# Performance work log

Hardware: AMD Instinct MI355X
Metric: run time of the kernel (lower is better)

The kernel has to match this reference:

```python
"""One inference step of a 4-layer YOCO-style hybrid decoder trunk: two multi-scale pooling layers, then two sliding-window GQA layers with attention sinks that share one K/V.

Per layer i:
  h += mixer_i(rmsnorm(h))
  h += convffn_i(rmsnorm(h))
  h += sigmoid(rmsnorm(h) @ Wg_i) * (p[i] @ Wp_i)
Layers 0..N_A-1 use the causal multi-scale pooling mixer. Layers N_A.. use sliding-window
(128) grouped-query attention with per-head sinks, QK-norm and a T5 relative bias table
shared by all layers. The attention reads one shared K/V computed once from the residual
stream at the end of layer N_A-1.

Inputs:
  x_prompt (BATCH, SEQ, D_MODEL), x_sample (DEC_BATCH, DEC_SEQ, D_MODEL)
  p_prompt (DEPTH, BATCH, SEQ, 256), p_sample (DEPTH, DEC_BATCH, DEC_SEQ, 256)
  state_pool (N_A, DEC_BATCH, POOL_BUF, D_MODEL)    last 15 normed pooling-mixer input rows
  state_conv (DEPTH, DEC_BATCH, CONV_BUF, 2*D_FF)   last 2 up-projected ConvFFN rows
  cache_k / cache_v (DEC_BATCH, WINDOW, N_KV, HEAD_DIM)  shared window K (post QK-norm) / V
  followed by the weights.
Returns the tuple
  (y_prompt (BATCH, SEQ, D_MODEL), y_sample (DEC_BATCH, DEC_SEQ, D_MODEL),
   state_pool_prompt (N_A, BATCH, POOL_BUF, D_MODEL), state_pool_sample (N_A, DEC_BATCH, POOL_BUF, D_MODEL),
   state_conv_prompt (DEPTH, BATCH, CONV_BUF, 2*D_FF), state_conv_sample (DEPTH, DEC_BATCH, CONV_BUF, 2*D_FF),
   cache_k_prompt (BATCH, WINDOW, N_KV, HEAD_DIM), cache_k_sample (DEC_BATCH, WINDOW, N_KV, HEAD_DIM),
   cache_v_prompt (BATCH, WINDOW, N_KV, HEAD_DIM), cache_v_sample (DEC_BATCH, WINDOW, N_KV, HEAD_DIM))
"""
import math
import jax, jax.numpy as jnp
from jax import lax

D_MODEL = 1024
BATCH = 2
SEQ = 8192
DEPTH = 4
DEC_BATCH = 128
DEC_SEQ = 4
PAST_LEN = 8192

N_A = DEPTH // 2
N_B = DEPTH - N_A
POOL_WINDOWS = (2, 4, 8, 16)
N_POOL_GROUPS = len(POOL_WINDOWS)
POOL_GROUP = D_MODEL // N_POOL_GROUPS
POOL_BUF = max(POOL_WINDOWS) - 1
HEAD_DIM = 64
N_HEADS = D_MODEL // HEAD_DIM
N_KV = 4
GROUP = N_HEADS // N_KV
WINDOW = 128
BLOCK = WINDOW
N_BUCKETS = 32
MAX_DISTANCE = 128
D_FF = 2816
CONV_W = 3
CONV_BUF = CONV_W - 1
PLE_DIM = 256
EPS = 1e-6


def rmsnorm(x, g):
    xf = x.astype(jnp.float32)
    y = xf * lax.rsqrt(jnp.mean(xf * xf, axis=-1, keepdims=True) + EPS)
    return (y * g.astype(jnp.float32)).astype(x.dtype)


def pool_mixer(xn, prefix, start, w_grp, scale):
    N, L, _ = xn.shape
    ext = jnp.concatenate([prefix.astype(xn.dtype), xn], axis=1).astype(jnp.float32)
    c = jnp.pad(jnp.cumsum(ext, axis=1), ((0, 0), (1, 0), (0, 0)))
    pos = start + jnp.arange(L)
    outs = []
    for g, w in enumerate(POOL_WINDOWS):
        sl = slice(g * POOL_GROUP, (g + 1) * POOL_GROUP)
        cg = c[:, :, sl]
        s = cg[:, POOL_BUF + 1:] - cg[:, POOL_BUF + 1 - w:POOL_BUF + 1 - w + L]
        cnt = jnp.minimum(pos + 1, w).astype(jnp.float32)
        outs.append(s / cnt[None, :, None] - ext[:, POOL_BUF:, sl])
    d = jnp.stack(outs, axis=2).astype(xn.dtype)
    y = jnp.einsum('nlgc,gcd->nlgd', d, w_grp).reshape(N, L, D_MODEL)
    return y * scale


def conv_ffn(xn, prefix, w_up, conv_w, conv_b, w_down):
    L = xn.shape[1]
    u = xn @ w_up
    ext = jnp.concatenate([prefix.astype(u.dtype), u], axis=1)
    c = conv_b + ext[:, 0:L] * conv_w[0]
    for k in range(1, CONV_W):
        c = c + ext[:, k:k + L] * conv_w[k]
    gate, val = jnp.split(c, 2, axis=-1)
    return (jax.nn.gelu(gate) * val) @ w_down, ext[:, -CONV_BUF:]


def t5_bucket(d):
    n = jnp.maximum(d, 0)
    max_exact = N_BUCKETS // 2
    nf = jnp.maximum(n, 1).astype(jnp.float32)
    large = max_exact + (jnp.log(nf / max_exact) / math.log(MAX_DISTANCE / max_exact)
                         * (N_BUCKETS - max_exact)).astype(jnp.int32)
    large = jnp.minimum(large, N_BUCKETS - 1)
    return jnp.where(n < max_exact, n, large)


def window_attention(q, k, v, bias, valid, sink):
    s = jnp.einsum('nbqhgd,nbjhd->nbhgqj', q, k).astype(jnp.float32) * (HEAD_DIM ** -0.5)
    s = jnp.where(valid[None, :, None, None], s + bias, -jnp.inf)
    sk = sink.astype(jnp.float32)[None, None, :, :, None, None]
    m = jnp.maximum(jnp.max(s, axis=-1, keepdims=True), sk)
    e = jnp.exp(s - m)
    p = e / (jnp.sum(e, axis=-1, keepdims=True) + jnp.exp(sk - m))
    return jnp.einsum('nbhgqj,nbjhd->nbqhgd', p.astype(v.dtype), v)


def shared_kv(h, kv_norm, w_k, w_v, k_norm):
    N, L, _ = h.shape
    xn = rmsnorm(h, kv_norm)
    k = rmsnorm((xn @ w_k).reshape(N, L, N_KV, HEAD_DIM), k_norm)
    v = (xn @ w_v).reshape(N, L, N_KV, HEAD_DIM)
    return k, v


def trunk(x, p, pool_prev, conv_prev, k_prev, v_prev, start, prompt, W):
    N, L, _ = x.shape
    h = x
    pool_new, conv_new = [], []
    nblk, qlen = (L // BLOCK, BLOCK) if prompt else (1, L)
    for i in range(DEPTH):
        if i == N_A:
            k_new, v_new = shared_kv(h, W['kv_norm'], W['w_k'], W['w_v'], W['k_norm'])
            if prompt:
                kb = k_new.reshape(N, nblk, BLOCK, N_KV, HEAD_DIM)
                vb = v_new.reshape(N, nblk, BLOCK, N_KV, HEAD_DIM)
                padb = ((0, 0), (1, 0), (0, 0), (0, 0), (0, 0))
                k_blk = jnp.concatenate([jnp.pad(kb[:, :-1], padb), kb], axis=2)
                v_blk = jnp.concatenate([jnp.pad(vb[:, :-1], padb), vb], axis=2)
                k_win, v_win = k_new[:, -WINDOW:], v_new[:, -WINDOW:]
                kj = jnp.arange(2 * BLOCK)[None, :]
                d = jnp.arange(BLOCK)[:, None] + BLOCK - kj
                valid = ((d >= 0) & (d < WINDOW))[None] & (
                    (jnp.arange(nblk)[:, None, None] > 0) | (kj >= BLOCK)[None])
            else:
                k_ext = jnp.concatenate([k_prev.astype(k_new.dtype), k_new], axis=1)
                v_ext = jnp.concatenate([v_prev.astype(v_new.dtype), v_new], axis=1)
                k_win, v_win = k_ext[:, -WINDOW:], v_ext[:, -WINDOW:]
                k_blk, v_blk = k_ext[:, None], v_ext[:, None]
                d = jnp.arange(L)[:, None] + WINDOW - jnp.arange(WINDOW + L)[None, :]
                valid = ((d >= 0) & (d < WINDOW))[None]
            bias = jnp.transpose(W['rel_bias'][t5_bucket(d)], (2, 0, 1))
            bias = bias.reshape(N_KV, GROUP, qlen, -1).astype(jnp.float32)
        xn = rmsnorm(h, W['norm_mix'][i])
        if i < N_A:
            pre = jnp.zeros((N, POOL_BUF, D_MODEL), xn.dtype) if prompt else pool_prev[i].astype(xn.dtype)
            h = h + pool_mixer(xn, pre, start, W['w_pool'][i], W['pool_scale'][i])
            pool_new.append(jnp.concatenate([pre, xn], axis=1)[:, -POOL_BUF:])
        else:
            j = i - N_A
            q = (xn @ W['w_q'][j]).reshape(N, nblk, qlen, N_KV, GROUP, HEAD_DIM)
            q = rmsnorm(q, W['q_norm'][j])
            o = window_attention(q, k_blk, v_blk, bias, valid, W['sinks'][j].reshape(N_KV, GROUP))
            h = h + o.reshape(N, L, D_MODEL) @ W['w_o'][j]
        xn = rmsnorm(h, W['norm_ffn'][i])
        cpre = jnp.zeros((N, CONV_BUF, 2 * D_FF), xn.dtype) if prompt else conv_prev[i]
        f, cstate = conv_ffn(xn, cpre, W['w_up'][i], W['conv_w'][i], W['conv_b'][i], W['w_down'][i])
        h = h + f
        conv_new.append(cstate)
        gate = jax.nn.sigmoid(rmsnorm(h, W['norm_ple'][i]) @ W['w_ple_gate'][i])
        h = h + gate * (p[i] @ W['w_ple_proj'][i])
    return h, jnp.stack(pool_new), jnp.stack(conv_new), k_win, v_win


def setup_inputs(seed: int = 0) -> dict:
    key = jax.random.key(seed)
    ks = iter(jax.random.split(key, 40))

    def nrm(shape, scale):
        return jax.random.normal(next(ks), shape, jnp.float32) * scale

    F2 = 2 * D_FF
    return {
        'x_prompt': nrm((BATCH, SEQ, D_MODEL), 1.0),
        'x_sample': nrm((DEC_BATCH, DEC_SEQ, D_MODEL), 1.0),
        'p_prompt': nrm((DEPTH, BATCH, SEQ, PLE_DIM), 1.0),
        'p_sample': nrm((DEPTH, DEC_BATCH, DEC_SEQ, PLE_DIM), 1.0),
        'state_pool': nrm((N_A, DEC_BATCH, POOL_BUF, D_MODEL), 1.0),
        'state_conv': nrm((DEPTH, DEC_BATCH, CONV_BUF, F2), 1.0),
        'cache_k': nrm((DEC_BATCH, WINDOW, N_KV, HEAD_DIM), 1.0),
        'cache_v': nrm((DEC_BATCH, WINDOW, N_KV, HEAD_DIM), 1.0),
        'norm_mix': 1.0 + nrm((DEPTH, D_MODEL), 0.05),
        'norm_ffn': 1.0 + nrm((DEPTH, D_MODEL), 0.05),
        'norm_ple': 1.0 + nrm((DEPTH, D_MODEL), 0.05),
        'w_pool': nrm((N_A, N_POOL_GROUPS, POOL_GROUP, POOL_GROUP), POOL_GROUP ** -0.5),
        'pool_scale': 1.0 + nrm((N_A, D_MODEL), 0.1),
        'kv_norm': 1.0 + nrm((D_MODEL,), 0.05),
        'w_k': nrm((D_MODEL, N_KV * HEAD_DIM), D_MODEL ** -0.5),
        'w_v': nrm((D_MODEL, N_KV * HEAD_DIM), D_MODEL ** -0.5),
        'k_norm': 1.0 + nrm((HEAD_DIM,), 0.05),
        'w_q': nrm((N_B, D_MODEL, D_MODEL), D_MODEL ** -0.5),
        'q_norm': 1.0 + nrm((N_B, HEAD_DIM), 0.05),
        'sinks': nrm((N_B, N_HEADS), 0.5),
        'w_o': nrm((N_B, D_MODEL, D_MODEL), D_MODEL ** -0.5),
        'rel_bias': nrm((N_BUCKETS, N_HEADS), 0.5),
        'w_up': nrm((DEPTH, D_MODEL, F2), D_MODEL ** -0.5),
        'conv_w': nrm((DEPTH, CONV_W, F2), 0.5),
        'conv_b': nrm((DEPTH, F2), 0.02),
        'w_down': nrm((DEPTH, D_FF, D_MODEL), D_FF ** -0.5),
        'w_ple_gate': nrm((DEPTH, D_MODEL, D_MODEL), D_MODEL ** -0.5),
        'w_ple_proj': nrm((DEPTH, PLE_DIM, D_MODEL), PLE_DIM ** -0.5),
    }


def reference(x_prompt, x_sample, p_prompt, p_sample, state_pool, state_conv, cache_k, cache_v,
              norm_mix, norm_ffn, norm_ple, w_pool, pool_scale, kv_norm, w_k, w_v, k_norm,
              w_q, q_norm, sinks, w_o, rel_bias, w_up, conv_w, conv_b, w_down, w_ple_gate, w_ple_proj):
    W = dict(norm_mix=norm_mix, norm_ffn=norm_ffn, norm_ple=norm_ple, w_pool=w_pool,
             pool_scale=pool_scale, kv_norm=kv_norm, w_k=w_k, w_v=w_v, k_norm=k_norm,
             w_q=w_q, q_norm=q_norm, sinks=sinks, w_o=w_o, rel_bias=rel_bias, w_up=w_up,
             conv_w=conv_w, conv_b=conv_b, w_down=w_down, w_ple_gate=w_ple_gate,
             w_ple_proj=w_ple_proj)
    y_prompt, pool_p, conv_p, k_p, v_p = trunk(x_prompt, p_prompt, None, None, None, None,
                                               0, True, W)
    y_sample, pool_s, conv_s, k_s, v_s = trunk(x_sample, p_sample, state_pool, state_conv,
                                               cache_k, cache_v, PAST_LEN, False, W)
    return (y_prompt, y_sample, pool_p, pool_s, conv_p, conv_s, k_p, k_s, v_p, v_s)
```

## Files before the change

kernel.hip:

```cpp
#include <hip/hip_runtime.h>
#include <cstdio>
#include <cstdint>

#ifndef MK_N_LAUNCHES
#define MK_N_LAUNCHES 1
#endif
#ifndef PROBE_REP_TYPE
#define PROBE_REP_TYPE -1
#endif
#ifndef PROBE_REPS
#define PROBE_REPS 0
#endif
#ifndef PROBE_DRY
#define PROBE_DRY 1
#endif

#define LAS __attribute__((address_space(3)))
#define GAS __attribute__((address_space(1)))
typedef unsigned short bf16_t;
typedef short bf16x8 __attribute__((ext_vector_type(8)));
typedef float f32x4 __attribute__((ext_vector_type(4)));
typedef float f32x2 __attribute__((ext_vector_type(2)));
typedef float f32x16 __attribute__((ext_vector_type(16)));
typedef unsigned u32x4 __attribute__((ext_vector_type(4)));
typedef unsigned u32x2 __attribute__((ext_vector_type(2)));
typedef __bf16 bf16x2_t __attribute__((ext_vector_type(2)));

constexpr int T = 16896, TP = 16384, D = 1024, FF = 2816, F2 = 5632, PLE = 256, SEQ = 8192, NSEQ = 128;
constexpr float EPS = 1e-6f;
constexpr float LOG2E = 1.4426950408889634f;
constexpr float QSCALE = 0.125f * LOG2E;
enum { I_XP = 0, I_XS, I_PP, I_PS, I_SPOOL, I_SCONV, I_CK, I_CV, I_NMIX, I_NFFN, I_NPLE, I_WPOOL, I_PSCALE, I_KVN, I_WK, I_WV, I_KN, I_WQ, I_QN, I_SINK, I_WO, I_RELB, I_WUP, I_CONVW, I_CONVB, I_WDN, I_WG, I_WPJ, N_IN };
constexpr size_t OFF_Y = 0, OFF_SPP = 17301504, OFF_SPS = 17362944, OFF_SCP = 21295104, OFF_SCS = 21385216, OFF_KP = 27152384, OFF_KS = 27217920, OFF_VP = 31412224, OFF_VS = 31477760, OUT_TOTAL = 35672064;
constexpr size_t MiB = 1u << 20;
constexpr size_t WS_CTL = 0, CTL_ZERO_BYTES = 32768;
constexpr size_t WS_BTAB = 1 * MiB;
constexpr size_t WS_WUP = 2 * MiB, WS_WDN = 46 * MiB, WS_WG = 68 * MiB, WS_WP = 76 * MiB, WS_WQK = 78 * MiB, WS_WV = 83 * MiB, WS_WO = 84 * MiB, WS_WPOOL = 88 * MiB;
constexpr size_t WS_PB = 89 * MiB, WS_PPJ = 122 * MiB, WS_HB0 = 155 * MiB, WS_SSQA = 188 * MiB, WS_SSQB = 190 * MiB, WS_SSQEA = WS_SSQA + 3 * MiB / 2, WS_SSQEB = WS_SSQB + 3 * MiB / 2;
constexpr size_t WS_ACT = 192 * MiB, WS_DQ = WS_ACT, WS_HB1 = WS_ACT + 33 * MiB;
constexpr size_t WS_KB = 283 * MiB, WS_VT = 292 * MiB, WS_KEXT = 301 * MiB, WS_VEXT = 311 * MiB, WS_UH = 321 * MiB, WS_END = 327 * MiB;
constexpr int KEXT_ROWS = 160;
constexpr int NB32 = T / 32;
__device__ __forceinline__ size_t kf_off(int kvh, int blk, int key, int e0) { return ((size_t)(kvh * NB32 + blk) * 2048) + (((e0 >> 4) * 2 + ((e0 >> 3) & 1)) * 32 + key) * 8; }
__device__ __forceinline__ size_t kxf_off(int sq, int kvh, int blk, int key, int e0) { return ((size_t)((sq * 4 + kvh) * 5 + blk) * 2048) + (((e0 >> 4) * 2 + ((e0 >> 3) & 1)) * 32 + key) * 8; }
__device__ __forceinline__ size_t vf_blk(int db, int s2, int hh, int dl) { return (size_t)((((db * 2 + s2) * 2 + hh) * 32 + dl) * 8); }
constexpr int CW_BAR = 4096;
constexpr int RING_BYTES = 131072, MISC_OFF = RING_BYTES + 320, SCR_OFF = RING_BYTES + 512, LDS_BYTES = 163840;
constexpr int SSQL_OFF = SCR_OFF + 13312;
static_assert(SSQL_OFF + 16384 <= LDS_BYTES, "LDS map");
constexpr int NWAVES = 8;
constexpr int NPHASES = 22;

__device__ __forceinline__ unsigned pk2(float lo, float hi) { f32x2 v = {lo, hi}; bf16x2_t b = __builtin_convertvector(v, bf16x2_t); return __builtin_bit_cast(unsigned, b); }
__device__ __forceinline__ float bf_lo(unsigned w) { return __builtin_bit_cast(float, w << 16); }
__device__ __forceinline__ float bf_hi(unsigned w) { return __builtin_bit_cast(float, w & 0xffff0000u); }
template <int CTRL> __device__ __forceinline__ float dppm(float x) { return __builtin_bit_cast(float, __builtin_amdgcn_update_dpp(0, __builtin_bit_cast(int, x), CTRL, 0xf, 0xf, false)); }
__device__ __forceinline__ float xor16_other(float x) { auto r = __builtin_amdgcn_permlane16_swap(__builtin_bit_cast(unsigned, x), __builtin_bit_cast(unsigned, x), false, false); const float a = __builtin_bit_cast(float, (unsigned)r[0]), b = __builtin_bit_cast(float, (unsigned)r[1]); return a + b - x; }
__device__ __forceinline__ float sum_x16(float x) { auto r = __builtin_amdgcn_permlane16_swap(__builtin_bit_cast(unsigned, x), __builtin_bit_cast(unsigned, x), false, false); return __builtin_bit_cast(float, (unsigned)r[0]) + __builtin_bit_cast(float, (unsigned)r[1]); }
__device__ __forceinline__ float sum_x32(float x) { auto r = __builtin_amdgcn_permlane32_swap(__builtin_bit_cast(unsigned, x), __builtin_bit_cast(unsigned, x), false, false); return __builtin_bit_cast(float, (unsigned)r[0]) + __builtin_bit_cast(float, (unsigned)r[1]); }
__device__ __forceinline__ float max_x32(float x) { auto r = __builtin_amdgcn_permlane32_swap(__builtin_bit_cast(unsigned, x), __builtin_bit_cast(unsigned, x), false, false); return fmaxf(__builtin_bit_cast(float, (unsigned)r[0]), __builtin_bit_cast(float, (unsigned)r[1])); }
__device__ __forceinline__ float row16_sum(float v) {
    v += dppm<0xB1>(v); v += dppm<0x4E>(v); v += dppm<0x141>(v); v += dppm<0x128>(v); return v;
}
__device__ __forceinline__ float wave_sum(float v) { v = row16_sum(v); v = sum_x16(v); v = sum_x32(v); return v; }
template <int CTRL> __device__ __forceinline__ float dppz(float x) { return __builtin_bit_cast(float, __builtin_amdgcn_update_dpp(0, __builtin_bit_cast(int, x), CTRL, 0xf, 0xf, true)); }
template <int SHR, int SHL> __device__ __forceinline__ float dpp2(float cur, float prev) {
    const int o = __builtin_amdgcn_update_dpp(0, __builtin_bit_cast(int, prev), SHL, 0xf, 0xf, true);
    return __builtin_bit_cast(float, __builtin_amdgcn_update_dpp(o, __builtin_bit_cast(int, cur), SHR, 0xf, 0xf, false));
}
template <int CTRL> __device__ __forceinline__ float dpp_old(float x, float old) { return __builtin_bit_cast(float, __builtin_amdgcn_update_dpp(__builtin_bit_cast(int, old), __builtin_bit_cast(int, x), CTRL, 0xf, 0xf, false)); }
__device__ __forceinline__ float rsq(float x) { return __builtin_amdgcn_rsqf(x); }
__device__ __forceinline__ float row_rstd(const float* ssq, int row) {
    const f32x4* p = (const f32x4*)(ssq + (size_t)row * 16);
    const f32x4 a = p[0], b = p[1], c = p[2], d = p[3];
    const float s = ((a.x + a.y) + (a.z + a.w)) + ((b.x + b.y) + (b.z + b.w)) + ((c.x + c.y) + (c.z + c.w)) + ((d.x + d.y) + (d.z + d.w));
    return rsq(s * (1.0f / 1024.0f) + EPS);
}
__device__ __forceinline__ float row_rstd4(const float* ssq, int row, int fq) {
    const f32x4 a = *(const f32x4*)(ssq + (size_t)row * 16 + 4 * fq);
    float s = (a.x + a.y) + (a.z + a.w);
    s = sum_x16(s); s = sum_x32(s);
    return rsq(s * (1.0f / 1024.0f) + EPS);
}
__device__ __forceinline__ float rstdE(const GAS float* ssqE, int sr, int fq) {
    const f32x4 a = *(const GAS f32x4*)(ssqE + (size_t)sr * 32 + 8 * fq), b = *(const GAS f32x4*)(ssqE + (size_t)sr * 32 + 8 * fq + 4);
    float s = ((a.x + a.y) + (a.z + a.w)) + ((b.x + b.y) + (b.z + b.w));
    s = sum_x16(s); s = sum_x32(s);
    return rsq(s * (1.0f / 1024.0f) + EPS);
}
#define CFENCE() asm volatile("" ::: "memory")
#define SFENCE() do { asm volatile("" ::: "memory"); __builtin_amdgcn_sched_barrier(0); } while (0)
__device__ __forceinline__ float gelu_tanh(float x) {
    const float inner = x * (1.0f + 0.044715f * x * x);
    const float t = __builtin_amdgcn_exp2f(-2.3022082f * inner);
    return x * __builtin_amdgcn_rcpf(1.0f + t);
}
__device__ __forceinline__ f32x2 gelu_tanh2(f32x2 x) {
    const f32x2 inner = x * (x * x * 0.044715f + 1.0f);
    const f32x2 z = inner * (-2.3022082f);
    f32x2 t; t.x = __builtin_amdgcn_exp2f(z.x); t.y = __builtin_amdgcn_exp2f(z.y);
    const f32x2 d = t + 1.0f;
    f32x2 r; r.x = __builtin_amdgcn_rcpf(d.x); r.y = __builtin_amdgcn_rcpf(d.y);
    return x * r;
}
__device__ __forceinline__ f32x4 gelu_tanh4(f32x4 v) { const f32x2 a = gelu_tanh2((f32x2){v.x, v.y}), b = gelu_tanh2((f32x2){v.z, v.w}); return (f32x4){a.x, a.y, b.x, b.y}; }
__device__ __forceinline__ float sigmoidf_(float x) { return __builtin_amdgcn_rcpf(1.0f + __builtin_amdgcn_exp2f(-LOG2E * x)); }
__device__ __forceinline__ int lane_id() { int l; asm volatile("v_mbcnt_lo_u32_b32 %0, -1, 0\n\tv_mbcnt_hi_u32_b32 %0, -1, %0" : "=v"(l)); return l; }
#define LDS_WAIT() asm volatile("s_waitcnt lgkmcnt(0)" ::: "memory")
#define VM_WAIT() asm volatile("s_waitcnt vmcnt(0)" ::: "memory")

__device__ __forceinline__ unsigned long long uni64(const char* p) {
    const unsigned long long v = (unsigned long long)p;
    return ((unsigned long long)(unsigned)__builtin_amdgcn_readfirstlane((int)(v >> 32)) << 32) | (unsigned)__builtin_amdgcn_readfirstlane((int)v);
}
__device__ __forceinline__ void glds16(const char* sbase_, unsigned voff, unsigned ldsdst) {
    unsigned keep; const unsigned long long sbase = uni64(sbase_);
    asm volatile("s_nop 4\n\ts_mov_b32 %0, m0\n\ts_mov_b32 m0, %3\n\ts_nop 0\n\tglobal_load_lds_dwordx4 %2, %1\n\ts_mov_b32 m0, %0" : "=&s"(keep) : "s"(sbase), "v"(voff), "s"(ldsdst) : "memory");
}
__device__ __forceinline__ void glds4(const char* sbase_, unsigned voff, unsigned ldsdst) {
    unsigned keep; const unsigned long long sbase = uni64(sbase_);
    asm volatile("s_nop 4\n\ts_mov_b32 %0, m0\n\ts_mov_b32 m0, %3\n\ts_nop 0\n\tglobal_load_lds_dword %2, %1\n\ts_mov_b32 m0, %0" : "=&s"(keep) : "s"(sbase), "v"(voff), "s"(ldsdst) : "memory");
}
namespace pg8 {
constexpr int BM = 256, BK = 64, HALF = 128, HTB = HALF * BK * 2, STAGE_BYTES = 8 * HTB, NXCD = 8, WGM = 8;
__host__ __device__ __forceinline__ int lds_byte(int r, int c) { const int st = (r >> 4) * 2 + (c >> 5), rr = r & 15, cc = c & 31, ob = rr * 64 + cc * 2; return st * 1024 + (ob ^ (((ob >> 9) & 1) << 5)); }
__host__ __device__ __forceinline__ void stage_rc(int b, int& R, int& C) { const int st = b / 1024, sb = b % 1024, swz = sb ^ (((sb >> 9) & 1) << 5); R = (st >> 1) * 16 + swz / 64; C = (st & 1) * 32 + (swz % 64) / 2; }
__host__ __device__ __forceinline__ int perm32(int rho) { const int n = rho >> 4, i = rho & 15; return 8 * (i >> 2) + 4 * n + (i & 3); }

struct Unit { int pm, pn; };
struct Gemm { const bf16_t* A; const bf16_t* Bt; int lda, ldb, K, a_pn; const bf16_t* AE; };

struct StaticOrder {
    int nM, nN, nwg, G, c;
    __device__ __forceinline__ void init(int M, int N, int G_, int c_) { nM = M / BM; nN = N / BM; nwg = nM * nN; G = G_; c = c_; }
    __device__ __forceinline__ bool next(int i, Unit& u) const {
        const int L = __builtin_amdgcn_readfirstlane(i * G + c); if (L < 0 || L >= nwg) return false;
        int wgid = L; { const int q = nwg / NXCD, r = nwg % NXCD, xcd = wgid % NXCD, off = wgid / NXCD; wgid = (xcd < r ? xcd * (q + 1) : r * (q + 1) + (xcd - r) * q) + off; }
        const int nig = WGM * nN, gid = wgid / nig, fm = gid * WGM, gsz = (nM - fm) < WGM ? (nM - fm) : WGM;
        u.pm = __builtin_amdgcn_readfirstlane(fm + ((wgid % nig) % gsz)); u.pn = __builtin_amdgcn_readfirstlane((wgid % nig) / gsz); return true;
    }
};

template <class Epi, bool ER, bool PA = false>
__device__ __forceinline__ void gemm_phase(LAS unsigned char* lds, LAS unsigned char* ebuf, const int tid, const Gemm g, const int M_, const int N_, const int G_, const int c_, const Epi& E) {
    StaticOrder S; S.init(M_, N_, G_, c_);
    const int wid = __builtin_amdgcn_readfirstlane(tid >> 6), lane = tid & 63, wr = wid >> 2, wc = wid & 3, fr = lane & 15, fq = lane >> 4;
    const int K = g.K, nt = K / BK;
    unsigned voffA, voffB;
    { int R, C; stage_rc(tid * 16, R, C); const int Rb = (R & ~31) + perm32(R & 31); const int Ra = PA ? (R & ~63) + 4 * (R & 15) + ((R >> 4) & 3) : R; voffA = (unsigned)(Ra * g.lda + C) * 2u; voffB = (unsigned)(Rb * g.ldb + C) * 2u; }
    const unsigned dvoffA = (unsigned)(64 * g.lda * 2), dvoffB = (unsigned)(64 * g.ldb * 2);
    const unsigned voffE = (unsigned)((tid >> 5) * g.lda) * 2u + (unsigned)(tid & 31) * 4u;
    const size_t kstep = (size_t)(BK * 2);
    const size_t hstepA = (size_t)HALF * g.lda * 2, hstepB = (size_t)HALF * g.ldb * 2;
    const size_t tstepA = 2 * hstepA, tstepB = 2 * hstepB;
    const size_t estep = (size_t)8 * g.lda * 2;
    const unsigned ldsw = (unsigned)wid * 1024u;
    const unsigned ldsbase = (unsigned)(uintptr_t)lds, ebase = (unsigned)(uintptr_t)ebuf;
#define PG8_SA(b, h) (((b) * 2 + (h)) * HTB)
#define PG8_SB(b, h) ((4 + (b) * 2 + (h)) * HTB)
#define PG8_STAGE(bufoff, gbase, voff) do { \
        glds16((const char*)(gbase), voff, (unsigned)__builtin_amdgcn_readfirstlane((int)(ldsbase + (unsigned)(bufoff) + ldsw))); \
        glds16((const char*)(gbase) + d##voff, voff, (unsigned)__builtin_amdgcn_readfirstlane((int)(ldsbase + (unsigned)(bufoff) + ldsw + 8192u))); } while (0)
#define PG8_ESTAGE(b, gbase) do { if constexpr (ER) glds4((const char*)(gbase), voffE, (unsigned)__builtin_amdgcn_readfirstlane((int)(ebase + (unsigned)((b) * 2048) + (unsigned)wid * 256u))); } while (0)
#define PG8_LDA(dst, b, h) do { _Pragma("unroll") for (int m = 0; m < 4; ++m) _Pragma("unroll") for (int k = 0; k < 2; ++k) dst[m][k] = *(const LAS bf16x8*)(lds + PG8_SA(b, h) + aoff + m * 2048 + k * 1024); } while (0)
#define PG8_LDB(dst, b, h) do { _Pragma("unroll") for (int n = 0; n < 2; ++n) _Pragma("unroll") for (int k = 0; k < 2; ++k) dst[n][k] = *(const LAS bf16x8*)(lds + PG8_SB(b, 0) + ((h) ? boff1 : boff0) + n * 2048 + k * 1024); } while (0)
#define PG8_LDE(b) do { if constexpr (ER) { Et[0] = *(const LAS bf16x8*)(ebuf + (b) * 2048 + eoff); Et[1] = *(const LAS bf16x8*)(ebuf + (b) * 2048 + eoff + 64); } } while (0)
#define PG8_MMA(ai, bj, At, Bt) do { __builtin_amdgcn_s_setprio(1); _Pragma("unroll") for (int m = 0; m < 4; ++m) _Pragma("unroll") for (int n = 0; n < 2; ++n) _Pragma("unroll") for (int k = 0; k < 2; ++k) \
        acc[ai][bj][m][n] = __builtin_amdgcn_mfma_f32_16x16x32_bf16(Bt[n][k], At[m][k], acc[ai][bj][m][n], 0, 0, 0); __builtin_amdgcn_s_setprio(0); } while (0)
#define PG8_EMMA() do { if constexpr (ER) { _Pragma("unroll") for (int n = 0; n < 2; ++n) _Pragma("unroll") for (int k = 0; k < 2; ++k) accE[n] = __builtin_amdgcn_mfma_f32_16x16x32_bf16(B0[n][k], Et[k], accE[n], 0, 0, 0); } } while (0)
#define PG8_WAIT_V(n) asm volatile("s_waitcnt vmcnt(" #n ")" ::: "memory")
#define PG8_WAIT_VL() do { if constexpr (ER) PG8_WAIT_V(9); else PG8_WAIT_V(8); } while (0)
#define PG8_WAIT_L(n) asm volatile("s_waitcnt lgkmcnt(" #n ")" ::: "memory")
#define PG8_BAR __builtin_amdgcn_s_barrier()
#define PG8_SCHED __builtin_amdgcn_sched_barrier(0)
    Unit cur{0, 0}, nxt{0, 0}; int ui = 0;
    if (!S.next(0, cur)) return;
    f32x4 acc[2][2][4][2]; f32x4 accE[2];
    { float z0 = 0.f; asm volatile("" : "+v"(z0));
#pragma unroll
    for (int a = 0; a < 2; ++a)
#pragma unroll
        for (int b = 0; b < 2; ++b)
#pragma unroll
            for (int m = 0; m < 4; ++m)
#pragma unroll
                for (int n = 0; n < 2; ++n) acc[a][b][m][n] = (f32x4){z0, z0, z0, z0};
    accE[0] = (f32x4){z0, z0, z0, z0}; accE[1] = (f32x4){z0, z0, z0, z0}; }
    bf16x8 At[4][2], B0[2][2], B1[2][2], Et[2];
    const char* cA = (const char*)g.A + (size_t)cur.pm * tstepA + (size_t)cur.pn * g.a_pn * 2; const char* cB = (const char*)g.Bt + (size_t)cur.pn * tstepB;
    const char* cE = (const char*)g.AE + (size_t)cur.pm * estep + (size_t)cur.pn * g.a_pn * 2;
    if constexpr (Epi::SSQL) { if (cur.pm < 64) { const char* sp = (const char*)E.ssq_panel(cur.pm);
        glds16(sp, (unsigned)tid * 16u, (unsigned)__builtin_amdgcn_readfirstlane((int)(ldsbase + (unsigned)SSQL_OFF + ldsw)));
        glds16(sp + 8192, (unsigned)tid * 16u, (unsigned)__builtin_amdgcn_readfirstlane((int)(ldsbase + (unsigned)SSQL_OFF + 8192u + ldsw))); } }
    PG8_STAGE(PG8_SB(0, 0), cB, voffB); PG8_STAGE(PG8_SB(0, 1), cB + hstepB, voffB); PG8_STAGE(PG8_SA(0, 0), cA, voffA); PG8_STAGE(PG8_SA(0, 1), cA + hstepA, voffA); PG8_ESTAGE(0, cE);
    if (wr == 1) PG8_BAR;
    if constexpr (ER) PG8_WAIT_V(3); else PG8_WAIT_V(2);
    PG8_BAR;
    PG8_STAGE(PG8_SB(1, 0), cB + kstep, voffB); PG8_STAGE(PG8_SA(1, 0), cA + kstep, voffA); PG8_STAGE(PG8_SB(1, 1), cB + hstepB + kstep, voffB);
    PG8_WAIT_V(6); PG8_BAR;
    const int l1 = lane_id(), fr1 = l1 & 15, fq1 = l1 >> 4;
    const int aoff = lds_byte(wr * 64 + fr1, fq1 * 8), boff = lds_byte(wc * 32 + fr1, fq1 * 8);
    const int eoff = fr1 * 128 + fq1 * 16;
    for (;;) {
        const bool has_next = S.next(ui + 1, nxt);
        const char* nA = has_next ? (const char*)g.A + (size_t)nxt.pm * tstepA + (size_t)nxt.pn * g.a_pn * 2 : cA; const char* nB = has_next ? (const char*)g.Bt + (size_t)nxt.pn * tstepB : cB;
        const char* nE = has_next ? (const char*)g.AE + (size_t)nxt.pm * estep + (size_t)nxt.pn * g.a_pn * 2 : cE;
#pragma nounroll
        for (int t = 0; t < nt; t += 2) {
            int o0 = ER ? wr * HTB : 0; if constexpr (ER) asm volatile("" : "+s"(o0));
            const int boff0 = boff + o0, boff1 = boff0 + (HTB - 2 * o0);
            const bool last = (t == nt - 2);
            const char* a1 = cA + (size_t)(t + 1) * kstep;
            const char* a2 = last ? nA : cA + (size_t)(t + 2) * kstep; const char* b2 = last ? nB : cB + (size_t)(t + 2) * kstep;
            const char* a3 = a2 + kstep; const char* b3 = b2 + kstep;
            const char* e1 = cE + (size_t)(t + 1) * kstep; const char* e2 = last ? nE : cE + (size_t)(t + 2) * kstep;
            PG8_LDB(B0, 0, 0); PG8_LDB(B1, 0, 1); PG8_SCHED; PG8_LDA(At, 0, 0); PG8_STAGE(PG8_SA(1, 1), a1 + hstepA, voffA); PG8_ESTAGE(1, e1);
            PG8_WAIT_VL(); PG8_WAIT_L(0); PG8_BAR; PG8_MMA(0, 0, At, B0); PG8_MMA(0, 1, At, B1); PG8_BAR; PG8_SCHED;
            PG8_LDA(At, 0, 1); PG8_LDE(0); PG8_STAGE(PG8_SB(0, 0), b2, voffB); PG8_STAGE(PG8_SB(0, 1), b2 + hstepB, voffB); PG8_STAGE(PG8_SA(0, 0), a2, voffA);
            PG8_WAIT_VL(); PG8_WAIT_L(0); PG8_BAR; PG8_MMA(1, 0, At, B0); PG8_MMA(1, 1, At, B1); PG8_EMMA(); PG8_BAR; PG8_SCHED;
            PG8_LDB(B0, 1, 0); PG8_LDB(B1, 1, 1); PG8_SCHED; PG8_LDA(At, 1, 0); PG8_STAGE(PG8_SA(0, 1), a2 + hstepA, voffA); PG8_ESTAGE(0, e2);
            PG8_WAIT_VL(); PG8_WAIT_L(0); PG8_BAR; PG8_MMA(0, 0, At, B0); PG8_MMA(0, 1, At, B1); PG8_BAR; PG8_SCHED;
            PG8_LDA(At, 1, 1); PG8_LDE(1); PG8_STAGE(PG8_SB(1, 0), b3, voffB); PG8_STAGE(PG8_SB(1, 1), b3 + hstepB, voffB); PG8_STAGE(PG8_SA(1, 0), a3, voffA);
            PG8_WAIT_VL(); PG8_WAIT_L(0); PG8_BAR; PG8_MMA(1, 0, At, B0); PG8_MMA(1, 1, At, B1); PG8_EMMA(); PG8_BAR; PG8_SCHED;
        }
        if (wr == 0) PG8_BAR;
        { const int l2 = lane_id(); if constexpr (Epi::SSQL) E(acc, accE, cur, wr, wc, l2 & 15, l2 >> 4, has_next ? nxt.pm : -1, ldsbase, wid); else E(acc, accE, cur, wr, wc, l2 & 15, l2 >> 4); }
        if (!has_next) break;
        { float z0 = 0.f; asm volatile("" : "+v"(z0));
#pragma unroll
        for (int a = 0; a < 2; ++a)
#pragma unroll
            for (int b = 0; b < 2; ++b)
#pragma unroll
                for (int m = 0; m < 4; ++m)
#pragma unroll
                    for (int n = 0; n < 2; ++n) acc[a][b][m][n] = (f32x4){z0, z0, z0, z0};
        accE[0] = (f32x4){z0, z0, z0, z0}; accE[1] = (f32x4){z0, z0, z0, z0}; }
        cur = nxt; cA = nA; cB = nB; cE = nE; ++ui;
        if (wr == 1) PG8_BAR;
    }
    PG8_WAIT_V(0);
    PG8_BAR;
#undef PG8_SA
#undef PG8_SB
#undef PG8_STAGE
#undef PG8_ESTAGE
#undef PG8_LDA
#undef PG8_LDB
#undef PG8_LDE
#undef PG8_MMA
#undef PG8_EMMA
#undef PG8_WAIT_V
#undef PG8_WAIT_VL
#undef PG8_WAIT_L
#undef PG8_BAR
#undef PG8_SCHED
}
}
using pg8::Unit;

struct Bases { const float* const* in; float* out; unsigned char* ws; };
template <class P> __device__ __forceinline__ P opaque_uniform(P p) {
    unsigned long long v = (unsigned long long)p; unsigned lo = __builtin_amdgcn_readfirstlane((unsigned)v), hi = __builtin_amdgcn_readfirstlane((unsigned)(v >> 32));
    asm volatile("" : "+s"(lo), "+s"(hi)); return (P)(((unsigned long long)hi << 32) | lo);
}
#define EPI_BASES(B) const float* const* in_ = (B).in; float* out0_ = (B).out; unsigned char* ws0_ = (B).ws; asm volatile("" : "+s"(out0_), "+s"(ws0_)); GAS float* const out_ = (GAS float*)out0_; GAS unsigned char* const ws_ = (GAS unsigned char*)ws0_; (void)in_; (void)out_; (void)ws_
__device__ __forceinline__ void ld_res8(const GAS void* base, bool f32src, size_t eoff, f32x4& a, f32x4& b) {
    if (f32src) { const GAS float* p = (const GAS float*)base + eoff; a = *(const GAS f32x4*)p; b = *(const GAS f32x4*)(p + 4); }
    else { const u32x4 w = *(const GAS u32x4*)((const GAS bf16_t*)base + eoff); a = (f32x4){bf_lo(w.x), bf_hi(w.x), bf_lo(w.y), bf_hi(w.y)}; b = (f32x4){bf_lo(w.z), bf_hi(w.z), bf_lo(w.w), bf_hi(w.w)}; }
}
struct EpiRes {
    static constexpr bool SSQL = false;
    Bases B; int src; int dry;
    template <bool F32, int NB>
    __device__ __forceinline__ void run(f32x4 (&acc)[2][2][4][2], f32x4 (&accE)[2], const Unit& u, int wr, int wc, int fr, int fq, const GAS void* rin_p, const GAS void* rin_s, GAS bf16_t* hb, GAS float* ssq, GAS float* ssqE) const {
        const int colb = u.pn * 256 + wc * 32 + 8 * fq;
        const int row0 = u.pm * 256 + wr * 64 + fr;
        const int sr = u.pm * 8 + (fr & 7), colE = colb + wr * 128;
        f32x4 e0, e1; ld_res8(rin_s, F32, (size_t)sr * D + colE, e0, e1);
        float sg[8];
#pragma unroll
        for (int b0 = 0; b0 < 8; b0 += NB) {
            f32x4 rf[F32 ? NB : 1][4]; u32x4 rb[F32 ? 1 : NB][2];
#pragma unroll
            for (int i = 0; i < NB; ++i) {
                const int g = b0 + i; const size_t ro = (size_t)(row0 + (g >> 2) * 128 + (g & 3) * 16) * D + colb;
#pragma unroll
                for (int bj = 0; bj < 2; ++bj) {
                    if (F32) { const GAS float* p = (const GAS float*)rin_p + ro + (bj ^ wr) * 128; rf[F32 ? i : 0][2 * bj] = *(const GAS f32x4*)p; rf[F32 ? i : 0][2 * bj + 1] = *(const GAS f32x4*)(p + 4); }
                    else rb[F32 ? 0 : i][bj] = *(const GAS u32x4*)((const GAS bf16_t*)rin_p + ro + (bj ^ wr) * 128);
                }
            }
            CFENCE();
#pragma unroll
            for (int i = 0; i < NB; ++i) {
                const int g = b0 + i, ai = g >> 2, m = g & 3;
                const int row = row0 + ai * 128 + m * 16;
                float s = 0.f;
#pragma unroll
                for (int bj = 0; bj < 2; ++bj) {
                    const int col = colb + (bj ^ wr) * 128;
                    f32x4 c0, c1;
                    if (F32) { c0 = rf[F32 ? i : 0][2 * bj]; c1 = rf[F32 ? i : 0][2 * bj + 1]; }
                    else { const u32x4 w = rb[F32 ? 0 : i][bj]; c0 = (f32x4){bf_lo(w.x), bf_hi(w.x), bf_lo(w.y), bf_hi(w.y)}; c1 = (f32x4){bf_lo(w.z), bf_hi(w.z), bf_lo(w.w), bf_hi(w.w)}; }
                    const f32x4 v0 = acc[ai][bj][m][0] + c0, v1 = acc[ai][bj][m][1] + c1;
                    u32x4 w; w.x = pk2(v0.x, v0.y); w.y = pk2(v0.z, v0.w); w.z = pk2(v1.x, v1.y); w.w = pk2(v1.z, v1.w);
                    if (!dry) *(GAS u32x4*)(hb + (size_t)row * D + col) = w;
                    s += (v0.x * v0.x + v0.y * v0.y) + (v0.z * v0.z + v0.w * v0.w) + (v1.x * v1.x + v1.y * v1.y) + (v1.z * v1.z + v1.w * v1.w);
                }
                s = sum_x16(s); s = sum_x32(s);
                sg[g] = s;
            }
            CFENCE();
        }
        if (!dry) {
#pragma unroll
            for (int ai = 0; ai < 2; ++ai) {
                const float v = fq == 0 ? sg[4 * ai] : (fq == 1 ? sg[4 * ai + 1] : (fq == 2 ? sg[4 * ai + 2] : sg[4 * ai + 3]));
                ssq[(size_t)(row0 + ai * 128 + fq * 16) * 16 + u.pn * 4 + wc] = v;
            }
        }
        {
            const f32x4 v0 = accE[0] + e0, v1 = accE[1] + e1;
            u32x4 w; w.x = pk2(v0.x, v0.y); w.y = pk2(v0.z, v0.w); w.z = pk2(v1.x, v1.y); w.w = pk2(v1.z, v1.w);
            float q = (v0.x * v0.x + v0.y * v0.y) + (v0.z * v0.z + v0.w * v0.w) + (v1.x * v1.x + v1.y * v1.y) + (v1.z * v1.z + v1.w * v1.w);
            q = sum_x16(q); q = sum_x32(q);
            if (fr < 8 && !dry) {
                *(GAS u32x4*)(hb + (size_t)(TP + sr) * D + colE) = w;
                if (fq == 0) ssqE[(size_t)sr * 32 + (u.pn * 4 + wc) * 2 + wr] = q;
            }
        }
    }
    __device__ __forceinline__ void operator()(f32x4 (&acc)[2][2][4][2], f32x4 (&accE)[2], const Unit& u, int wr, int wc, int fr, int fq) const {
        EPI_BASES(B);
        const bool f32src = (src == 0);
        const GAS void* rin_p = f32src ? (const GAS void*)in_[I_XP] : (const GAS void*)(ws_ + (src == 1 ? WS_HB1 : WS_HB0));
        const GAS void* rin_s = f32src ? (const GAS void*)in_[I_XS] : (const GAS void*)((const GAS bf16_t*)rin_p + (size_t)TP * D);
        GAS bf16_t* hb = (GAS bf16_t*)(ws_ + WS_HB0); GAS float* ssq = (GAS float*)(ws_ + WS_SSQA); GAS float* ssqE = (GAS float*)(ws_ + WS_SSQEA);
        if (f32src) run<true, 2>(acc, accE, u, wr, wc, fr, fq, rin_p, rin_s, hb, ssq, ssqE);
        else run<false, 4>(acc, accE, u, wr, wc, fr, fq, rin_p, rin_s, hb, ssq, ssqE);
    }
};
struct EpiBf16 {
    static constexpr bool SSQL = false;
    Bases B;
    __device__ __forceinline__ void operator()(f32x4 (&acc)[2][2][4][2], f32x4 (&accE)[2], const Unit& u, int wr, int wc, int fr, int fq) const {
        EPI_BASES(B);
        GAS bf16_t* O = (GAS bf16_t*)(ws_ + WS_PPJ); constexpr int ldc = D;
        const int colb = u.pn * 256 + wc * 32 + 8 * fq;
#pragma unroll
        for (int ai = 0; ai < 2; ++ai)
#pragma unroll
            for (int m = 0; m < 4; ++m) {
                const int row = u.pm * 256 + ai * 128 + wr * 64 + m * 16 + fr;
#pragma unroll
                for (int bj = 0; bj < 2; ++bj) {
                    const f32x4 v0 = acc[ai][bj][m][0], v1 = acc[ai][bj][m][1];
                    u32x4 w; w.x = pk2(v0.x, v0.y); w.y = pk2(v0.z, v0.w); w.z = pk2(v1.x, v1.y); w.w = pk2(v1.z, v1.w);
                    *(GAS u32x4*)(O + (size_t)row * ldc + colb + (bj ^ wr) * 128) = w;
                }
            }
        if (fr < 8) {
            const f32x4 v0 = accE[0], v1 = accE[1];
            u32x4 w; w.x = pk2(v0.x, v0.y); w.y = pk2(v0.z, v0.w); w.z = pk2(v1.x, v1.y); w.w = pk2(v1.z, v1.w);
            *(GAS u32x4*)(O + (size_t)(TP + u.pm * 8 + fr) * ldc + colb + wr * 128) = w;
        }
    }
};
struct EpiPle {
    static constexpr bool SSQL = false;
    Bases B; int write_hb; int last; int dry;
    __device__ __forceinline__ void operator()(f32x4 (&acc)[2][2][4][2], f32x4 (&accE)[2], const Unit& u, int wr, int wc, int fr, int fq) const {
        EPI_BASES(B);
        const GAS float* ssq = (const GAS float*)(ws_ + WS_SSQA); const GAS bf16_t* pp = (const GAS bf16_t*)(ws_ + WS_PPJ); const GAS bf16_t* hin = (const GAS bf16_t*)(ws_ + WS_HB0); GAS bf16_t* hb1 = (GAS bf16_t*)(ws_ + WS_HB1); GAS float* y = out_;
        GAS float* ssq_out = (GAS float*)(ws_ + WS_SSQB); const GAS float* ssqE = (const GAS float*)(ws_ + WS_SSQEA); GAS float* ssqE_out = (GAS float*)(ws_ + WS_SSQEB);
        const int colb = u.pn * 256 + wc * 32 + 8 * fq;
        const int row0 = u.pm * 256 + wr * 64 + fr;
#pragma unroll
        for (int b0 = 0; b0 < 8; b0 += 2) {
            f32x4 bsq[2]; u32x4 bh[2][2], bp[2][2];
#pragma unroll
            for (int i = 0; i < 2; ++i) {
                const int g = b0 + i, r1 = row0 + (g >> 2) * 128 + (g & 3) * 16;
                bsq[i] = *(const GAS f32x4*)(ssq + (size_t)r1 * 16 + 4 * fq);
#pragma unroll
                for (int bj = 0; bj < 2; ++bj) { const size_t o = (size_t)r1 * D + colb + (bj ^ wr) * 128; bh[i][bj] = *(const GAS u32x4*)(hin + o); bp[i][bj] = *(const GAS u32x4*)(pp + o); }
            }
            CFENCE();
#pragma unroll
            for (int i = 0; i < 2; ++i) {
                const int g = b0 + i, ai = g >> 2, m = g & 3;
                const int row = row0 + ai * 128 + m * 16;
                const f32x4 csq = bsq[i];
                float rsg; { float q = (csq.x + csq.y) + (csq.z + csq.w); q = sum_x16(q); q = sum_x32(q); rsg = rsq(q * (1.0f / 1024.0f) + EPS); }
                float s = 0.f;
#pragma unroll
                for (int bj = 0; bj < 2; ++bj) {
                    const int col = colb + (bj ^ wr) * 128;
                    const u32x4 pw = bp[i][bj], hw = bh[i][bj];
                    const f32x4 a0 = acc[ai][bj][m][0] * rsg, a1 = acc[ai][bj][m][1] * rsg;
                    f32x4 v0, v1;
                    v0.x = bf_lo(hw.x) + sigmoidf_(a0.x) * bf_lo(pw.x); v0.y = bf_hi(hw.x) + sigmoidf_(a0.y) * bf_hi(pw.x);
                    v0.z = bf_lo(hw.y) + sigmoidf_(a0.z) * bf_lo(pw.y); v0.w = bf_hi(hw.y) + sigmoidf_(a0.w) * bf_hi(pw.y);
                    v1.x = bf_lo(hw.z) + sigmoidf_(a1.x) * bf_lo(pw.z); v1.y = bf_hi(hw.z) + sigmoidf_(a1.y) * bf_hi(pw.z);
                    v1.z = bf_lo(hw.w) + sigmoidf_(a1.z) * bf_lo(pw.w); v1.w = bf_hi(hw.w) + sigmoidf_(a1.w) * bf_hi(pw.w);
                    if (!dry) {
                        if (last) { GAS float* yp = y + (size_t)row * D + col; *(GAS f32x4*)yp = v0; *(GAS f32x4*)(yp + 4) = v1; }
                        else { u32x4 w; w.x = pk2(v0.x, v0.y); w.y = pk2(v0.z, v0.w); w.z = pk2(v1.x, v1.y); w.w = pk2(v1.z, v1.w); *(GAS u32x4*)(hb1 + (size_t)row * D + col) = w; }
                    }
                    if (write_hb) s += (v0.x * v0.x + v0.y * v0.y) + (v0.z * v0.z + v0.w * v0.w) + (v1.x * v1.x + v1.y * v1.y) + (v1.z * v1.z + v1.w * v1.w);
                }
                if (write_hb && !dry) {
                    s = sum_x16(s); s = sum_x32(s);
                    if (fq == 0) ssq_out[(size_t)row * 16 + u.pn * 4 + wc] = s;
                }
            }
            CFENCE();
        }
        {
            const int sr = u.pm * 8 + (fr & 7), colE = colb + wr * 128;
            const float rse = rstdE(ssqE, sr, fq);
            const size_t o = (size_t)(TP + sr) * D + colE;
            const u32x4 hw = *(const GAS u32x4*)(hin + o), pw = *(const GAS u32x4*)(pp + o);
            const f32x4 a0 = accE[0] * rse, a1 = accE[1] * rse;
            f32x4 v0, v1;
            v0.x = bf_lo(hw.x) + sigmoidf_(a0.x) * bf_lo(pw.x); v0.y = bf_hi(hw.x) + sigmoidf_(a0.y) * bf_hi(pw.x);
            v0.z = bf_lo(hw.y) + sigmoidf_(a0.z) * bf_lo(pw.y); v0.w = bf_hi(hw.y) + sigmoidf_(a0.w) * bf_hi(pw.y);
            v1.x = bf_lo(hw.z) + sigmoidf_(a1.x) * bf_lo(pw.z); v1.y = bf_hi(hw.z) + sigmoidf_(a1.y) * bf_hi(pw.z);
            v1.z = bf_lo(hw.w) + sigmoidf_(a1.z) * bf_lo(pw.w); v1.w = bf_hi(hw.w) + sigmoidf_(a1.w) * bf_hi(pw.w);
            float q = (v0.x * v0.x + v0.y * v0.y) + (v0.z * v0.z + v0.w * v0.w) + (v1.x * v1.x + v1.y * v1.y) + (v1.z * v1.z + v1.w * v1.w);
            q = sum_x16(q); q = sum_x32(q);
            if (fr < 8 && !dry) {
                if (last) { *(GAS f32x4*)(y + o) = v0; *(GAS f32x4*)(y + o + 4) = v1; }
                else { u32x4 w; w.x = pk2(v0.x, v0.y); w.y = pk2(v0.z, v0.w); w.z = pk2(v1.x, v1.y); w.w = pk2(v1.z, v1.w); *(GAS u32x4*)(hb1 + o) = w; }
                if (write_hb && fq == 0) ssqE_out[(size_t)sr * 32 + (u.pn * 4 + wc) * 2 + wr] = q;
            }
        }
    }
};
struct EpiQ {
    static constexpr bool SSQL = false;
    Bases B; int jq; LAS float* XQ;
    __device__ __forceinline__ void operator()(f32x4 (&acc)[2][2][4][2], f32x4 (&accE)[2], const Unit& u, int wr, int wc, int fr, int fq) const {
        EPI_BASES(B);
        const GAS float* ssq = (const GAS float*)(ws_ + WS_SSQB); const GAS float* ssqE = (const GAS float*)(ws_ + WS_SSQEB); const GAS float* qn = (const GAS float*)in_[I_QN] + jq * 64;
        GAS bf16_t* Q = (GAS bf16_t*)(ws_ + WS_DQ);
        const int head = u.pn * 4 + wc;
        f32x4 nv[2][2];
#pragma unroll
        for (int bj = 0; bj < 2; ++bj)
#pragma unroll
            for (int n = 0; n < 2; ++n) nv[bj][n] = *(const GAS f32x4*)(qn + 32 * (bj ^ wr) + 8 * fq + 4 * n) * QSCALE;
        f32x4 nsq = *(const GAS f32x4*)(ssq + (size_t)(u.pm * 256 + wr * 64 + fr) * 16 + 4 * fq);
#pragma unroll
        for (int ai = 0; ai < 2; ++ai)
#pragma unroll
            for (int m = 0; m < 4; ++m) {
                const int row = u.pm * 256 + ai * 128 + wr * 64 + m * 16 + fr;
                const f32x4 csq = nsq;
                if (ai * 4 + m < 7) { const int g1 = ai * 4 + m + 1; nsq = *(const GAS f32x4*)(ssq + (size_t)(u.pm * 256 + (g1 >> 2) * 128 + wr * 64 + (g1 & 3) * 16 + fr) * 16 + 4 * fq); }
                CFENCE();
                float rs; { float q = (csq.x + csq.y) + (csq.z + csq.w); q = sum_x16(q); q = sum_x32(q); rs = rsq(q * (1.0f / 1024.0f) + EPS); }
                f32x4 v[2][2]; float ss = 0.f;
#pragma unroll
                for (int bj = 0; bj < 2; ++bj)
#pragma unroll
                    for (int n = 0; n < 2; ++n) { v[bj][n] = acc[ai][bj][m][n] * rs; const f32x4 x = v[bj][n]; ss += (x.x * x.x + x.y * x.y) + (x.z * x.z + x.w * x.w); }
                ss = sum_x16(ss); ss = sum_x32(ss);
                const float hr = rsq(ss * (1.0f / 64.0f) + EPS);
#pragma unroll
                for (int bj = 0; bj < 2; ++bj) {
                    const f32x4 o0 = v[bj][0] * hr * nv[bj][0], o1 = v[bj][1] * hr * nv[bj][1];
                    u32x4 w; w.x = pk2(o0.x, o0.y); w.y = pk2(o0.z, o0.w); w.z = pk2(o1.x, o1.y); w.w = pk2(o1.z, o1.w);
                    *(GAS u32x4*)(Q + (size_t)row * D + head * 64 + 32 * (bj ^ wr) + 8 * fq) = w;
                }
                CFENCE();
            }
        {
            const int sr = u.pm * 8 + (fr & 7);
            const float rse = rstdE(ssqE, sr, fq);
            const f32x4 v0 = accE[0] * rse, v1 = accE[1] * rse;
            float ss = (v0.x * v0.x + v0.y * v0.y) + (v0.z * v0.z + v0.w * v0.w) + (v1.x * v1.x + v1.y * v1.y) + (v1.z * v1.z + v1.w * v1.w);
            ss = sum_x16(ss); ss = sum_x32(ss);
            if (fq == 0) XQ[(wr * 4 + wc) * 16 + fr] = ss;
            LDS_WAIT(); __builtin_amdgcn_s_barrier(); CFENCE();
            ss += XQ[((1 - wr) * 4 + wc) * 16 + fr];
            const float hr = rsq(ss * (1.0f / 64.0f) + EPS);
            const f32x4 o0 = v0 * hr * nv[0][0], o1 = v1 * hr * nv[0][1];
            u32x4 w; w.x = pk2(o0.x, o0.y); w.y = pk2(o0.z, o0.w); w.z = pk2(o1.x, o1.y); w.w = pk2(o1.z, o1.w);
            if (fr < 8) *(GAS u32x4*)(Q + (size_t)(TP + sr) * D + head * 64 + 32 * wr + 8 * fq) = w;
            __builtin_amdgcn_s_barrier();
        }
    }
};
struct EpiK {
    static constexpr bool SSQL = false;
    Bases B;
    __device__ __forceinline__ void operator()(f32x4 (&acc)[2][2][4][2], f32x4 (&accE)[2], const Unit& u, int wr, int wc, int fr, int fq) const {
        EPI_BASES(B);
        const GAS float* ssq = (const GAS float*)(ws_ + WS_SSQB); const GAS float* ssqE = (const GAS float*)(ws_ + WS_SSQEB); const GAS float* kn = (const GAS float*)in_[I_KN];
        GAS bf16_t* Kb = (GAS bf16_t*)(ws_ + WS_KB); GAS bf16_t* Kext = (GAS bf16_t*)(ws_ + WS_KEXT); GAS float* out = out_;
        const bool sample = u.pm >= 64;
        const int head = wc;
        f32x4 nv[2][2];
#pragma unroll
        for (int bj = 0; bj < 2; ++bj)
#pragma unroll
            for (int n = 0; n < 2; ++n) nv[bj][n] = *(const GAS f32x4*)(kn + 32 * bj + 8 * fq + 4 * n);
        f32x4 sq[8];
#pragma unroll
        for (int g = 0; g < 8; ++g) {
            const int row = u.pm * 256 + (g >> 2) * 128 + wr * 64 + (g & 3) * 16 + fr;
            if (!sample) sq[g] = *(const GAS f32x4*)(ssq + (size_t)row * 16 + 4 * fq);
            else sq[g] = *(const GAS f32x4*)(ssqE + (size_t)(row - TP) * 32 + 8 * fq) + *(const GAS f32x4*)(ssqE + (size_t)(row - TP) * 32 + 8 * fq + 4);
        }
        float rsv[8];
#pragma unroll
        for (int g = 0; g < 8; ++g) { float q = (sq[g].x + sq[g].y) + (sq[g].z + sq[g].w); q = sum_x16(q); q = sum_x32(q); rsv[g] = rsq(q * (1.0f / 1024.0f) + EPS); }
#pragma unroll
        for (int ai = 0; ai < 2; ++ai)
#pragma unroll
            for (int m = 0; m < 4; ++m) {
                const int row = u.pm * 256 + ai * 128 + wr * 64 + m * 16 + fr;
                const float rs = rsv[ai * 4 + m];
                f32x4 v[2][2]; float ss = 0.f;
#pragma unroll
                for (int bj = 0; bj < 2; ++bj)
#pragma unroll
                    for (int n = 0; n < 2; ++n) { v[bj][n] = acc[ai][bj][m][n] * rs; const f32x4 x = v[bj][n]; ss += (x.x * x.x + x.y * x.y) + (x.z * x.z + x.w * x.w); }
                ss = sum_x16(ss); ss = sum_x32(ss);
                const float hr = rsq(ss * (1.0f / 64.0f) + EPS);
#pragma unroll
                for (int bj = 0; bj < 2; ++bj) {
                    const f32x4 o0 = v[bj][0] * hr * nv[bj][0], o1 = v[bj][1] * hr * nv[bj][1];
                    u32x4 w; w.x = pk2(o0.x, o0.y); w.y = pk2(o0.z, o0.w); w.z = pk2(o1.x, o1.y); w.w = pk2(o1.z, o1.w);
                    const int e0 = 32 * bj + 8 * fq;
                    if (!sample) {
                        *(GAS u32x4*)(Kb + kf_off(head, row >> 5, row & 31, e0)) = w;
                        const int t = row & (SEQ - 1);
                        if (t >= SEQ - 128) { GAS float* op = out + OFF_KP + ((size_t)((row >> 13) * 128 + (t - (SEQ - 128)))) * 256 + head * 64 + e0; *(GAS f32x4*)op = o0; *(GAS f32x4*)(op + 4) = o1; }
                    } else {
                        const int s = row - TP, sq = s >> 2, t = s & 3;
                        *(GAS u32x4*)(Kext + kxf_off(sq, head, 4, t, e0)) = w;
                        GAS float* op = out + OFF_KS + ((size_t)(sq * 128 + 124 + t)) * 256 + head * 64 + e0; *(GAS f32x4*)op = o0; *(GAS f32x4*)(op + 4) = o1;
                    }
                }
                CFENCE();
            }
    }
};
struct EpiVt {
    static constexpr bool SSQL = false;
    Bases B;
    __device__ __forceinline__ void operator()(f32x4 (&acc)[2][2][4][2], f32x4 (&accE)[2], const Unit& u, int wr, int wc, int fr, int fq) const {
        EPI_BASES(B);
        const GAS float* ssq = (const GAS float*)(ws_ + WS_SSQB); const GAS float* ssqE = (const GAS float*)(ws_ + WS_SSQEB); GAS bf16_t* Vt = (GAS bf16_t*)(ws_ + WS_VT); GAS bf16_t* Vext = (GAS bf16_t*)(ws_ + WS_VEXT); GAS float* out = out_;
        const int a = fq & 1;
#pragma unroll
        for (int bj = 0; bj < 2; ++bj) {
            const int tk0 = u.pn * 256 + bj * 128 + wc * 32 + 8 * fq;
            float rs[8];
#pragma unroll
            for (int e = 0; e < 8; ++e) {
                float q = (u.pn < 64) ? ssq[(size_t)(tk0 + e) * 16 + fr] : ssqE[(size_t)(tk0 + e - TP) * 32 + fr] + ssqE[(size_t)(tk0 + e - TP) * 32 + 16 + fr];
                q = row16_sum(q);
                rs[e] = rsq(q * (1.0f / 1024.0f) + EPS);
            }
            CFENCE();
#pragma unroll
            for (int ai = 0; ai < 2; ++ai)
#pragma unroll
                for (int m = 0; m < 4; ++m) {
                    const int d = ai * 128 + wr * 64 + m * 16 + fr;
                    f32x4 v0 = acc[ai][bj][m][0], v1 = acc[ai][bj][m][1];
                    v0.x *= rs[0]; v0.y *= rs[1]; v0.z *= rs[2]; v0.w *= rs[3]; v1.x *= rs[4]; v1.y *= rs[5]; v1.z *= rs[6]; v1.w *= rs[7];
                    u32x2 w0, w1; w0.x = pk2(v0.x, v0.y); w0.y = pk2(v0.z, v0.w); w1.x = pk2(v1.x, v1.y); w1.y = pk2(v1.z, v1.w);
                    const int kvh = d >> 6, db = (d >> 5) & 1, dl = d & 31, s2 = (tk0 >> 4) & 1;
                    if (u.pn < 64) {
                        GAS bf16_t* vp = Vt + (size_t)(kvh * NB32 + (tk0 >> 5)) * 2048 + 4 * a;
                        *(GAS u32x2*)(vp + vf_blk(db, s2, 0, dl)) = w0; *(GAS u32x2*)(vp + vf_blk(db, s2, 1, dl)) = w1;
                    }
                    if (u.pn < 64) {
                        if ((u.pn & 31) == 31 && bj == 1) {
                            const int b = u.pn >> 5, w = wc * 32 + 8 * fq;
                            GAS float* op = out + OFF_VP + ((size_t)(b * 128 + w)) * 256 + d;
                            op[0] = v0.x; op[256] = v0.y; op[512] = v0.z; op[768] = v0.w; op[1024] = v1.x; op[1280] = v1.y; op[1536] = v1.z; op[1792] = v1.w;
                        }
                    } else {
                        const int sq = (tk0 - TP) >> 2;
                        *(GAS u32x2*)(Vext + (size_t)((sq * 4 + kvh) * 5 + 4) * 2048 + vf_blk(db, 0, 0, dl)) = w0;
                        *(GAS u32x2*)(Vext + (size_t)(((sq + 1) * 4 + kvh) * 5 + 4) * 2048 + vf_blk(db, 0, 0, dl)) = w1;
                        GAS float* op = out + OFF_VS + ((size_t)(sq * 128 + 124)) * 256 + d;
                        op[0] = v0.x; op[256] = v0.y; op[512] = v0.z; op[768] = v0.w;
                        GAS float* op2 = op + (size_t)128 * 256;
                        op2[0] = v1.x; op2[256] = v1.y; op2[512] = v1.z; op2[768] = v1.w;
                    }
                    CFENCE();
                }
        }
    }
};
struct EpiUp {
    static constexpr bool SSQL = true;
    Bases B; int layer; LAS float* X; int dry;
    __device__ __forceinline__ const float* ssq_panel(int pm) const { return (const float*)(B.ws + WS_SSQA) + (size_t)pm * 256 * 16; }
    __device__ __forceinline__ void operator()(f32x4 (&acc)[2][2][4][2], f32x4 (&accE)[2], const Unit& u, int wr, int wc, int fr, int fq, int next_pm, unsigned ldsbase, int wid) const {
        if (dry == 1) return;
        EPI_BASES(B);
        const GAS float* ssq = (const GAS float*)(ws_ + WS_SSQA); const GAS float* ssqE = (const GAS float*)(ws_ + WS_SSQEA);
        const GAS float* cw = (const GAS float*)in_[I_CONVW] + (size_t)layer * 3 * F2; const GAS float* cb = (const GAS float*)in_[I_CONVB] + (size_t)layer * F2; const GAS float* st_in = (const GAS float*)in_[I_SCONV] + (size_t)layer * NSEQ * 2 * F2;
        GAS bf16_t* act = (GAS bf16_t*)(ws_ + WS_ACT); GAS float* uh = (GAS float*)(ws_ + WS_UH); GAS float* st_p = out_ + OFF_SCP + (size_t)layer * 2 * 2 * F2; GAS float* st_s = out_ + OFF_SCS + (size_t)layer * NSEQ * 2 * F2;
        const bool sample = u.pm >= 64;
        const int f0 = u.pn * 128 + wc * 32 + 8 * fq;
        const int rbase = u.pm * 256 + wr * 64 + 4 * fr;
        const LAS float* SSQL_ = (const LAS float*)((LAS unsigned char*)X - SCR_OFF + SSQL_OFF);
        f32x4 cwn[4];
        { const int colc0 = f0; cwn[0] = *(const GAS f32x4*)(cw + colc0); cwn[1] = *(const GAS f32x4*)(cw + F2 + colc0); cwn[2] = *(const GAS f32x4*)(cw + 2 * F2 + colc0); cwn[3] = *(const GAS f32x4*)(cb + colc0); }
        {
            f32x4 sq[8];
#pragma unroll
            for (int g = 0; g < 8; ++g) {
                const int row = rbase + (g >> 2) * 128 + (g & 3);
                if (!sample) sq[g] = *(const LAS f32x4*)(SSQL_ + (row - u.pm * 256) * 16 + 4 * fq);
                else sq[g] = *(const GAS f32x4*)(ssqE + (size_t)(row - TP) * 32 + 8 * fq) + *(const GAS f32x4*)(ssqE + (size_t)(row - TP) * 32 + 8 * fq + 4);
            }
#pragma unroll
            for (int g = 0; g < 8; ++g) {
                float q = (sq[g].x + sq[g].y) + (sq[g].z + sq[g].w); q = sum_x16(q); q = sum_x32(q);
                const float rs = rsq(q * (1.0f / 1024.0f) + EPS);
#pragma unroll
                for (int bj = 0; bj < 2; ++bj) { acc[g >> 2][bj][g & 3][0] *= rs; acc[g >> 2][bj][g & 3][1] *= rs; }
            }
            SFENCE();
        }
#define EPIUP_NEXT_SSQ() do { if (next_pm >= 0 && next_pm < 64) { const char* sp = (const char*)ssq_panel(next_pm); const unsigned tid16 = (unsigned)(wid * 64 + lane_id()) * 16u, ldsw = (unsigned)wid * 1024u; \
            glds16(sp, tid16, (unsigned)__builtin_amdgcn_readfirstlane((int)(ldsbase + (unsigned)SSQL_OFF + ldsw))); \
            glds16(sp + 8192, tid16, (unsigned)__builtin_amdgcn_readfirstlane((int)(ldsbase + (unsigned)SSQL_OFF + 8192u + ldsw))); } } while (0)
        if (dry == 2) { LDS_WAIT(); __builtin_amdgcn_s_barrier(); EPIUP_NEXT_SSQ(); return; }
        const int sq0 = (rbase - TP) >> 2;
        if (!sample) {
            if (fr == 15) {
#pragma unroll
                for (int ai = 0; ai < 2; ++ai)
#pragma unroll
                    for (int bj = 0; bj < 2; ++bj)
#pragma unroll
                        for (int k = 0; k < 2; ++k) {
                            LAS float* x = X + ((((wr * 4 + wc) * 2 + ai) * 2 + bj) * 2 + k) * 32 + fq * 8;
                            *(LAS f32x4*)x = acc[ai][bj][2 + k][0]; *(LAS f32x4*)(x + 4) = acc[ai][bj][2 + k][1];
                        }
            }
            if (wr == 0 && fr == 0) {
#pragma unroll
                for (int k = 0; k < 2; ++k)
#pragma unroll
                    for (int bj = 0; bj < 2; ++bj) { GAS float* p = uh + ((size_t)(u.pm * 4 + k)) * F2 + bj * FF + f0; *(GAS f32x4*)p = acc[0][bj][k][0]; *(GAS f32x4*)(p + 4) = acc[0][bj][k][1]; }
            }
            if (wr == 1 && fr == 15) {
#pragma unroll
                for (int k = 0; k < 2; ++k)
#pragma unroll
                    for (int bj = 0; bj < 2; ++bj) { GAS float* p = uh + ((size_t)(u.pm * 4 + 2 + k)) * F2 + bj * FF + f0; *(GAS f32x4*)p = acc[1][bj][2 + k][0]; *(GAS f32x4*)(p + 4) = acc[1][bj][2 + k][1]; }
                if ((u.pm & 31) == 31) {
#pragma unroll
                    for (int k = 0; k < 2; ++k)
#pragma unroll
                        for (int bj = 0; bj < 2; ++bj) { GAS float* p = st_p + ((size_t)((u.pm >> 5) * 2 + k)) * F2 + bj * FF + f0; *(GAS f32x4*)p = acc[1][bj][2 + k][0]; *(GAS f32x4*)(p + 4) = acc[1][bj][2 + k][1]; }
                }
            }
        } else {
#pragma unroll
            for (int ai = 0; ai < 2; ++ai)
#pragma unroll
                for (int k = 0; k < 2; ++k) {
#pragma unroll
                    for (int bj = 0; bj < 2; ++bj) { GAS float* p = st_s + ((size_t)((sq0 + 32 * ai) * 2 + k)) * F2 + bj * FF + f0; *(GAS f32x4*)p = acc[ai][bj][2 + k][0]; *(GAS f32x4*)(p + 4) = acc[ai][bj][2 + k][1]; }
                    CFENCE();
                }
        }
        LDS_WAIT(); __builtin_amdgcn_s_barrier(); SFENCE();
        EPIUP_NEXT_SSQ();
#undef EPIUP_NEXT_SSQ
        if (dry == 3) { __builtin_amdgcn_s_barrier(); return; }
#pragma unroll
        for (int bj = 0; bj < 2; ++bj)
#pragma unroll
            for (int n = 0; n < 2; ++n) {
                const int colc = bj * FF + f0 + 4 * n;
                const f32x4 w0 = cwn[0], w1 = cwn[1], w2 = cwn[2], bb = cwn[3];
                if (bj * 2 + n < 3) {
                    const int sl = bj * 2 + n + 1, cn = (sl >> 1) * FF + f0 + 4 * (sl & 1);
                    cwn[0] = *(const GAS f32x4*)(cw + cn); cwn[1] = *(const GAS f32x4*)(cw + F2 + cn); cwn[2] = *(const GAS f32x4*)(cw + 2 * F2 + cn); cwn[3] = *(const GAS f32x4*)(cb + cn);
                }
                SFENCE();
#pragma unroll
                for (int ai = 0; ai < 2; ++ai) {
                    f32x4 V2 = (f32x4){0.f, 0.f, 0.f, 0.f}, V3 = (f32x4){0.f, 0.f, 0.f, 0.f};
                    if (!sample) {
                        const bool has = !(ai == 0 && wr == 0);
                        const int swr = (ai == 0) ? 0 : (wr == 0 ? 1 : 0), sai = (ai == 1 && wr == 1) ? 1 : 0;
                        if (has && fr == 0) {
                            const LAS float* x = X + ((((swr * 4 + wc) * 2 + sai) * 2 + bj) * 2) * 32 + fq * 8 + 4 * n;
                            V2 = *(const LAS f32x4*)x; V3 = *(const LAS f32x4*)(x + 32);
                        }
                    } else {
                        const GAS float* sp = st_in + ((size_t)((sq0 + 32 * ai) * 2)) * F2 + colc;
                        V2 = *(const GAS f32x4*)sp; V3 = *(const GAS f32x4*)(sp + F2);
                    }
                    const f32x4 a0 = acc[ai][bj][0][n], a1 = acc[ai][bj][1][n], a2 = acc[ai][bj][2][n], a3 = acc[ai][bj][3][n];
                    f32x4 R2, R3;
                    if (!sample) {
                        R2.x = dpp_old<0x111>(a2.x, V2.x); R2.y = dpp_old<0x111>(a2.y, V2.y); R2.z = dpp_old<0x111>(a2.z, V2.z); R2.w = dpp_old<0x111>(a2.w, V2.w);
                        R3.x = dpp_old<0x111>(a3.x, V3.x); R3.y = dpp_old<0x111>(a3.y, V3.y); R3.z = dpp_old<0x111>(a3.z, V3.z); R3.w = dpp_old<0x111>(a3.w, V3.w);
                    } else { R2 = V2; R3 = V3; }
                    f32x4 c0 = bb + w0 * R2 + w1 * R3 + w2 * a0;
                    f32x4 c1 = bb + w0 * R3 + w1 * a0 + w2 * a1;
                    f32x4 c2 = bb + w0 * a0 + w1 * a1 + w2 * a2;
                    f32x4 c3 = bb + w0 * a1 + w1 * a2 + w2 * a3;
                    if (bj == 0) {
                        c0 = gelu_tanh4(c0); c1 = gelu_tanh4(c1); c2 = gelu_tanh4(c2); c3 = gelu_tanh4(c3);
                    }
                    acc[ai][bj][0][n] = c0; acc[ai][bj][1][n] = c1; acc[ai][bj][2][n] = c2; acc[ai][bj][3][n] = c3;
                    asm volatile("" : "+v"(acc[ai][bj][0][n]), "+v"(acc[ai][bj][1][n]), "+v"(acc[ai][bj][2][n]), "+v"(acc[ai][bj][3][n]));
                }
            }
        if (dry == 4) { __builtin_amdgcn_s_barrier(); return; }
#pragma unroll
        for (int ai = 0; ai < 2; ++ai)
#pragma unroll
            for (int m = 0; m < 4; ++m) {
                const int row = rbase + ai * 128 + m;
                const f32x4 a0 = acc[ai][0][m][0] * acc[ai][1][m][0], a1 = acc[ai][0][m][1] * acc[ai][1][m][1];
                u32x4 w; w.x = pk2(a0.x, a0.y); w.y = pk2(a0.z, a0.w); w.z = pk2(a1.x, a1.y); w.w = pk2(a1.z, a1.w);
                const bool skip = (!sample) && ai == 0 && wr == 0 && m < 2 && fr == 0;
                if (!skip) *(GAS u32x4*)(act + (size_t)row * FF + f0) = w;
                SFENCE();
            }
        __builtin_amdgcn_s_barrier();
    }
};

#define XB_TMO      128
#define XB_XCNT(j)  (256  + 64 * (j))
#define XB_XSUB(j)  (1280 + 64 * (j))
#define XB_XGEN(j)  (2304 + 64 * (j))
#define XB_TOP      3328
#define XB_TOPGEN   3392
#define XCD_BAR_WORDS 3456
#define XB_SPIN_CAP (1u << 20)
__device__ __forceinline__ unsigned xb_ld(unsigned* p)              { return __hip_atomic_load(p, __ATOMIC_RELAXED, __HIP_MEMORY_SCOPE_AGENT); }
__device__ __forceinline__ unsigned xb_add(unsigned* p, unsigned v) { return __hip_atomic_fetch_add(p, v, __ATOMIC_RELAXED, __HIP_MEMORY_SCOPE_AGENT); }
__device__ __forceinline__ unsigned xb_xcc_id() { return (unsigned)__builtin_amdgcn_s_getreg((3 << 11) | 20) & 0xFu; }
#define XB_SPIN(cond, bar) do { unsigned _sp = 0; while (cond) { __builtin_amdgcn_s_sleep(1); \
    if ((++_sp & 255u) == 0u) { if (xb_ld(&(bar)[XB_TMO])) break; if (_sp > XB_SPIN_CAP) { atomicAdd(&(bar)[XB_TMO], 1u); break; } } } } while (0)
struct XcdBarrier { unsigned* bar; unsigned x; volatile LAS unsigned* st; };
__device__ __forceinline__ XcdBarrier xcd_barrier_post(unsigned* bar, volatile LAS unsigned* st, int tid) {
    XcdBarrier b; b.bar = bar; b.x = xb_xcc_id(); b.st = st;
    if (tid == 0) (void)xb_add(&bar[XB_XCNT(b.x)], 1u);
    return b;
}
__device__ __forceinline__ void xcd_barrier_complete(unsigned* bar, unsigned x, unsigned& nloc, unsigned& nx) {
    const unsigned G = gridDim.x * gridDim.y * gridDim.z;
    unsigned sum, cnt, mine, sp = 0u;
    for (;;) {
        sum = 0u; cnt = 0u; mine = 0u;
#pragma unroll
        for (unsigned j = 0; j < 16; ++j) { const unsigned c = xb_ld(&bar[XB_XCNT(j)]); sum += c; cnt += (c > 0u) ? 1u : 0u; mine = (j == x) ? c : mine; }
        if (sum == G) break;
        __builtin_amdgcn_s_sleep(1);
        if ((++sp & 255u) == 0u) { if (xb_ld(&bar[XB_TMO])) break; if (sp > XB_SPIN_CAP) { atomicAdd(&bar[XB_TMO], 1u); break; } }
    }
    nloc = mine > 0u ? mine : 1u; nx = cnt > 0u ? cnt : 1u;
}
__device__ __forceinline__ void xcd_barrier(const XcdBarrier& b, int tid) {
    asm volatile("s_waitcnt vmcnt(0)" ::: "memory");
    __syncthreads();
    if (tid == 0) {
        unsigned* bar = b.bar;
        __builtin_amdgcn_s_waitcnt(0);
        unsigned nloc = b.st[0], nx = b.st[1];
        if (nloc == 0u) { xcd_barrier_complete(bar, b.x, nloc, nx); b.st[0] = nloc; b.st[1] = nx; }
        const unsigned old = xb_add(&bar[XB_XSUB(b.x)], 1u);
        const unsigned gen = old / nloc;
        if (old + 1u == (gen + 1u) * nloc) {
            __builtin_amdgcn_fence(__ATOMIC_RELEASE, "agent");
            asm volatile("s_waitcnt vmcnt(0)" ::: "memory");
            const unsigned og = xb_add(&bar[XB_TOP], 1u);
            const unsigned tg = og / nx, target = (tg + 1u) * nx;
            if (og + 1u != target) XB_SPIN((int)(xb_ld(&bar[XB_TOP]) - target) < 0, bar);
            (void)xb_add(&bar[XB_XGEN(b.x)], 1u);
            __builtin_amdgcn_fence(__ATOMIC_ACQUIRE, "agent");
            asm volatile("s_waitcnt vmcnt(0)" ::: "memory");
        } else {
            XB_SPIN(xb_ld(&bar[XB_XGEN(b.x)]) == gen, bar);
            __builtin_amdgcn_fence(__ATOMIC_ACQUIRE, "agent");
            asm volatile("s_waitcnt vmcnt(0)" ::: "memory");
        }
    }
    __syncthreads();
}

constexpr int MAXPROG = 48;
struct Args { const float* in[N_IN]; float* out; unsigned char* ws; int ph_lo, ph_hi, li, pad; unsigned prog[MAXPROG]; };
struct Frame {
    LAS unsigned char* lds; int wave, vcu, G;
    const float* const* in; float* out; unsigned char* ws;
};
template <class X> __device__ __forceinline__ X* wsp(const Frame& F, size_t off) { return (X*)(F.ws + off); }
__device__ __forceinline__ int ftid(const Frame& F) { return F.wave * 64 + lane_id(); }

struct WJob { const float* W; int ldw; bf16_t* WT; int ldt, k0, n0, orow0; const float* ks; const float* ns; };
struct WVals { float v[32]; float nsc; f32x4 k0v, k1v; };
__device__ __forceinline__ void job_load(const WJob& j, int lane, WVals& x) {
    const int nn = lane & 31;
    x.nsc = j.ns ? j.ns[j.n0 + nn] : 1.0f;
    const int c = lane & 7;
    x.k0v = (f32x4){1.f, 1.f, 1.f, 1.f}; x.k1v = (f32x4){1.f, 1.f, 1.f, 1.f};
    if (j.ks) { x.k0v = *(const f32x4*)(j.ks + j.k0 + 8 * c); x.k1v = *(const f32x4*)(j.ks + j.k0 + 8 * c + 4); }
#pragma unroll
    for (int i = 0; i < 32; ++i) x.v[i] = j.W[(size_t)(j.k0 + 2 * i + (lane >> 5)) * j.ldw + j.n0 + nn];
}
__device__ __forceinline__ void job_finish(const WJob& j, const WVals& x, LAS float* scr, int lane) {
    const int nn = lane & 31;
#pragma unroll
    for (int i = 0; i < 32; ++i) scr[(2 * i + (lane >> 5)) * 33 + nn] = x.v[i] * x.nsc;
    LDS_WAIT(); asm volatile("" ::: "memory");
    const int c = lane & 7;
#pragma unroll
    for (int jj = 0; jj < 4; ++jj) { const int n = (lane >> 3) + 8 * jj; const LAS float* s = scr + (8 * c) * 33 + n;
        u32x4 o; o.x = pk2(s[0 * 33] * x.k0v.x, s[1 * 33] * x.k0v.y); o.y = pk2(s[2 * 33] * x.k0v.z, s[3 * 33] * x.k0v.w); o.z = pk2(s[4 * 33] * x.k1v.x, s[5 * 33] * x.k1v.y); o.w = pk2(s[6 * 33] * x.k1v.z, s[7 * 33] * x.k1v.w);
        *(u32x4*)(j.WT + (size_t)(j.orow0 + n) * j.ldt + j.k0 + 8 * c) = o; }
    LDS_WAIT(); asm volatile("" ::: "memory");
}
__device__ __forceinline__ int map_up(int n0) { return n0 < FF ? 256 * (n0 >> 7) + (n0 & 127) : 256 * ((n0 - FF) >> 7) + 128 + ((n0 - FF) & 127); }
__device__ __forceinline__ int map_head(int n0) { const int head = n0 >> 6, bj = (n0 >> 5) & 1; return 256 * (head >> 2) + 128 * bj + 32 * (head & 3); }
__device__ __forceinline__ WJob make_job(const float* W, int K, int N, bf16_t* WT, int ldt, const float* ks, const float* ns, int maptype, int r) {
    const int nblk = N / 32, kb = r / nblk, nb = r % nblk, n0 = 32 * nb;
    const int orow0 = maptype == 1 ? map_up(n0) : (maptype == 2 ? map_head(n0) : n0);
    return WJob{W, N, WT, ldt, 64 * kb, n0, orow0, ks, ns};
}

template <bool BF> __device__ __forceinline__ f32x2 ld2(const void* src, size_t e) {
    if (BF) { const unsigned w = *(const unsigned*)((const bf16_t*)src + e); return (f32x2){bf_lo(w), bf_hi(w)}; }
    else return *(const f32x2*)((const float*)src + e);
}
template <int W, bool OUT, bool BF>
__device__ __forceinline__ void pool_block16(const void* hsrc, int b, int t0, int blk, const LAS float* rsL, float g0, float g1, int c0, float (&r0)[16], float (&r1)[16], float& S0, float& S1, bf16_t* Dq, float* st_out, const LAS unsigned char* rows) {
    f32x2 v[16];
#pragma unroll
    for (int kk = 0; kk < 16; ++kk) { const int t = t0 + blk * 16 + kk - 16;
        if (OUT) { const unsigned w = *(const LAS unsigned*)(rows + (blk * 16 + kk - 16) * 2048 + 2 * c0); v[kk] = (f32x2){bf_lo(w), bf_hi(w)}; }
        else v[kk] = ld2<BF>(hsrc, ((size_t)(b * SEQ + (t < 0 ? 0 : t))) * D + c0); }
#pragma unroll
    for (int kk = 0; kk < 16; ++kk) {
        const int k = blk * 16 + kk, t = t0 + k - 16;
        const float rs = rsL[k]; const float x0 = v[kk].x * rs * g0, x1 = v[kk].y * rs * g1;
        S0 += x0 - r0[(kk - W) & 15]; r0[kk] = x0; S1 += x1 - r1[(kk - W) & 15]; r1[kk] = x1;
        if (OUT) {
            const int cnt = (t + 1 < W) ? t + 1 : W; const float inv = 1.0f / (float)cnt;
            *(unsigned*)(Dq + ((size_t)(b * SEQ + t)) * D + c0) = pk2(S0 * inv - x0, S1 * inv - x1);
            if (t >= SEQ - 15) {
                const f32x2 xv = ld2<BF>(hsrc, ((size_t)(b * SEQ + t)) * D + c0);
                f32x2 o = {xv.x * rs * g0, xv.y * rs * g1}; *(f32x2*)(st_out + ((size_t)(b * 15 + t - (SEQ - 15))) * D + c0) = o; }
        }
    }
}
template <int W, bool BF>
__device__ __forceinline__ void pool_cols_prompt(const void* hsrc, int b, int t0, const LAS float* rsL, const float* gm, bf16_t* Dq, float* st_out, int tid, const LAS unsigned char* rows) {
    const int c0 = 2 * tid; const float g0 = gm[c0], g1 = gm[c0 + 1];
    float r0[16], r1[16];
#pragma unroll
    for (int k = 0; k < 16; ++k) { r0[k] = 0.f; r1[k] = 0.f; }
    float S0 = 0.f, S1 = 0.f;
    pool_block16<W, false, BF>(hsrc, b, t0, 0, rsL, g0, g1, c0, r0, r1, S0, S1, Dq, st_out, rows);
    for (int blk = 1; blk < 5; ++blk) pool_block16<W, true, BF>(hsrc, b, t0, blk, rsL, g0, g1, c0, r0, r1, S0, S1, Dq, st_out, rows);
}
template <int W, bool BF>
__device__ __forceinline__ void pool_cols_sample(const void* hs, const float* st_in, int sq, const LAS float* rsL, const float* gm, bf16_t* Dq, float* st_out, int tid) {
    const int c0 = 2 * tid; const float g0 = gm[c0], g1 = gm[c0 + 1];
    float r0[16], r1[16]; float S0 = 0.f, S1 = 0.f;
    r0[0] = 0.f; r1[0] = 0.f;
#pragma unroll
    for (int k = 1; k < 16; ++k) { const f32x2 v = *(const f32x2*)(st_in + ((size_t)(sq * 15 + k - 1)) * D + c0); r0[k] = v.x; r1[k] = v.y; }
#pragma unroll
    for (int k = 16 - W; k < 16; ++k) { S0 += r0[k]; S1 += r1[k]; }
#pragma unroll
    for (int k = 5; k < 16; ++k) { f32x2 o = {r0[k], r1[k]}; *(f32x2*)(st_out + ((size_t)(sq * 15 + k - 5)) * D + c0) = o; }
    const float inv = 1.0f / (float)W;
#pragma unroll
    for (int kk = 0; kk < 4; ++kk) {
        const f32x2 v = ld2<BF>(hs, ((size_t)(sq * 4 + kk)) * D + c0); const float rs = rsL[kk];
        const float x0 = v.x * rs * g0, x1 = v.y * rs * g1;
        S0 += x0 - r0[(kk - W) & 15]; r0[kk] = x0; S1 += x1 - r1[(kk - W) & 15]; r1[kk] = x1;
        *(unsigned*)(Dq + ((size_t)(TP + sq * 4 + kk)) * D + c0) = pk2(S0 * inv - x0, S1 * inv - x1);
        f32x2 o = {x0, x1}; *(f32x2*)(st_out + ((size_t)(sq * 15 + 11 + kk)) * D + c0) = o;
    }
}
template <bool BF> __device__ __forceinline__ void row_load16(const void* src, size_t rowoff, int lane, f32x4 (&v)[4]) {
    if (BF) { const u32x4* p = (const u32x4*)((const bf16_t*)src + rowoff) + lane;
#pragma unroll
        for (int j = 0; j < 2; ++j) { const u32x4 w = p[64 * j]; v[2 * j] = (f32x4){bf_lo(w.x), bf_hi(w.x), bf_lo(w.y), bf_hi(w.y)}; v[2 * j + 1] = (f32x4){bf_lo(w.z), bf_hi(w.z), bf_lo(w.w), bf_hi(w.w)}; } }
    else { const f32x4* p = (const f32x4*)((const float*)src + rowoff) + lane;
#pragma unroll
        for (int j = 0; j < 4; ++j) v[j] = p[64 * j]; }
}
__device__ __forceinline__ float ssq16(const f32x4 (&v)[4]) {
    float q = 0.f;
#pragma unroll
    for (int j = 0; j < 4; ++j) q += (v[j].x * v[j].x + v[j].y * v[j].y) + (v[j].z * v[j].z + v[j].w * v[j].w);
    return wave_sum(q);
}
template <bool BF>
__device__ __forceinline__ void poolprep_phase(const Frame& F, int layer, const void* hp, const void* hs) {
    LAS float* rsL = (LAS float*)(F.lds + SCR_OFF);
    const int tid = ftid(F), lane = tid & 63;
    const float* gm = F.in[I_NMIX] + layer * D;
    bf16_t* Dq = wsp<bf16_t>(F, WS_DQ);
    float* stp = F.out + OFF_SPP + (size_t)layer * 2 * 15 * D;
    float* sts = F.out + OFF_SPS + (size_t)layer * NSEQ * 15 * D;
    const float* st_in = F.in[I_SPOOL] + (size_t)layer * NSEQ * 15 * D;
    __syncthreads();
    for (int ci = F.vcu; ci < 256; ci += F.G) {
        const int b = ci >> 7, t0 = (ci & 127) * 64;
        {
#pragma unroll
            for (int half = 0; half < 2; ++half) {
                f32x4 v[5][4];
#pragma unroll
                for (int i = 0; i < 5; ++i) { const int k = F.wave + 8 * (5 * half + i), t = t0 - 16 + k; row_load16<BF>(hp, ((size_t)(b * SEQ + (t < 0 ? 0 : t))) * D, lane, v[i]); }
#pragma unroll
                for (int i = 0; i < 5; ++i) { const int k = F.wave + 8 * (5 * half + i), t = t0 - 16 + k; const float q = ssq16(v[i]);
                    if (lane == 0) rsL[k] = (t >= 0) ? rsq(q * (1.0f / D) + EPS) : 0.f;
                    if (k >= 16) {
                        LAS unsigned char* rr = F.lds + (k - 16) * 2048;
                        if (BF) {
#pragma unroll
                            for (int j = 0; j < 2; ++j) { u32x4 w; w.x = pk2(v[i][2 * j].x, v[i][2 * j].y); w.y = pk2(v[i][2 * j].z, v[i][2 * j].w); w.z = pk2(v[i][2 * j + 1].x, v[i][2 * j + 1].y); w.w = pk2(v[i][2 * j + 1].z, v[i][2 * j + 1].w);
                                *(LAS u32x4*)(rr + (64 * j + lane) * 16) = w; }
                        } else {
#pragma unroll
                            for (int j = 0; j < 4; ++j) { u32x2 w; w.x = pk2(v[i][j].x, v[i][j].y); w.y = pk2(v[i][j].z, v[i][j].w); *(LAS u32x2*)(rr + (64 * j + lane) * 8) = w; }
                        }
                    } }
            }
        }
        __syncthreads();
        const int g = tid >> 7;
        if (g == 0) pool_cols_prompt<2, BF>(hp, b, t0, rsL, gm, Dq, stp, tid, F.lds);
        else if (g == 1) pool_cols_prompt<4, BF>(hp, b, t0, rsL, gm, Dq, stp, tid, F.lds);
        else if (g == 2) pool_cols_prompt<8, BF>(hp, b, t0, rsL, gm, Dq, stp, tid, F.lds);
        else pool_cols_prompt<16, BF>(hp, b, t0, rsL, gm, Dq, stp, tid, F.lds);
        __syncthreads();
    }
    for (int sq = F.vcu; sq < NSEQ; sq += F.G) {
        if (F.wave < 4) { f32x4 v[4]; row_load16<BF>(hs, ((size_t)(sq * 4 + F.wave)) * D, lane, v); const float r = rsq(ssq16(v) * (1.0f / D) + EPS); if (lane == 0) rsL[F.wave] = r; }
        __syncthreads();
        const int g = tid >> 7;
        if (g == 0) pool_cols_sample<2, BF>(hs, st_in, sq, rsL, gm, Dq, sts, tid);
        else if (g == 1) pool_cols_sample<4, BF>(hs, st_in, sq, rsL, gm, Dq, sts, tid);
        else if (g == 2) pool_cols_sample<8, BF>(hs, st_in, sq, rsL, gm, Dq, sts, tid);
        else pool_cols_sample<16, BF>(hs, st_in, sq, rsL, gm, Dq, sts, tid);
        __syncthreads();
    }
}

__device__ __forceinline__ int t5_bucket(int n) {
    if (n < 16) return n;
    int l = 16 + (int)(logf((float)n / 16.0f) / 2.0794415416798357f * 16.0f);
    return l < 31 ? l : 31;
}
__device__ __forceinline__ WJob layer_job(const Frame& F, int l, int it) {
    constexpr int I_UP = 16 * 176, I_DN = 44 * 32, I_G = 16 * 32, I_PJ = 4 * 32, I_Q = 16 * 32, I_KV = 16 * 8, I_O = 16 * 32, I_PL = 4 * 8;
    int r = it;
    if (r < I_UP) return make_job(F.in[I_WUP] + (size_t)l * D * F2, D, F2, wsp<bf16_t>(F, WS_WUP) + (size_t)l * F2 * D, D, F.in[I_NFFN] + l * D, nullptr, 1, r); r -= I_UP;
    if (r < I_DN) return make_job(F.in[I_WDN] + (size_t)l * FF * D, FF, D, wsp<bf16_t>(F, WS_WDN) + (size_t)l * D * FF, FF, nullptr, nullptr, 0, r); r -= I_DN;
    if (r < I_G) return make_job(F.in[I_WG] + (size_t)l * D * D, D, D, wsp<bf16_t>(F, WS_WG) + (size_t)l * D * D, D, F.in[I_NPLE] + l * D, nullptr, 0, r); r -= I_G;
    if (r < I_PJ) return make_job(F.in[I_WPJ] + (size_t)l * PLE * D, PLE, D, wsp<bf16_t>(F, WS_WP) + (size_t)l * D * PLE, PLE, nullptr, nullptr, 0, r); r -= I_PJ;
    if (l < 2) { const int g = r / I_PL, ig = l * 4 + g; r -= g * I_PL;
        return make_job(F.in[I_WPOOL] + (size_t)ig * 65536, 256, 256, wsp<bf16_t>(F, WS_WPOOL) + (size_t)ig * 65536, 256, nullptr, F.in[I_PSCALE] + ig * 256, 0, r); }
    const int j = l - 2;
    if (r < I_Q) return make_job(F.in[I_WQ] + (size_t)j * D * D, D, D, wsp<bf16_t>(F, WS_WQK) + (size_t)(j ? 1280 : 0) * D, D, F.in[I_NMIX] + (2 + j) * D, nullptr, 2, r); r -= I_Q;
    if (r < I_O) return make_job(F.in[I_WO] + (size_t)j * D * D, D, D, wsp<bf16_t>(F, WS_WO) + (size_t)j * D * D, D, nullptr, nullptr, 0, r); r -= I_O;
    if (r < I_KV) return make_job(F.in[I_WK], D, 256, wsp<bf16_t>(F, WS_WQK) + (size_t)1024 * D, D, F.in[I_KVN], nullptr, 2, r); r -= I_KV;
    return make_job(F.in[I_WV], D, 256, wsp<bf16_t>(F, WS_WV), D, F.in[I_KVN], nullptr, 0, r);
}
__device__ __forceinline__ void convert_layer_weights(const Frame& F, int l, int wi, int nw, LAS float* scr, int lane) {
    constexpr int I_UP = 16 * 176, I_DN = 44 * 32, I_G = 16 * 32, I_PJ = 4 * 32, I_Q = 16 * 32, I_KV = 16 * 8, I_O = 16 * 32, I_PL = 4 * 8;
    const int n_common = I_UP + I_DN + I_G + I_PJ;
    const int n_items = n_common + (l < 2 ? 4 * I_PL : I_Q + I_O + (l == 2 ? 2 * I_KV : 0));
    int it = wi; if (it >= n_items) return;
    WJob A = layer_job(F, l, it), B = A; WVals xa, xb;
    job_load(A, lane, xa);
    for (;;) {
        int itn = it + nw; bool hn = itn < n_items;
        if (hn) { B = layer_job(F, l, itn); job_load(B, lane, xb); }
        job_finish(A, xa, scr, lane);
        if (!hn) break;
        it = itn; itn = it + nw; hn = itn < n_items;
        if (hn) { A = layer_job(F, l, itn); job_load(A, lane, xa); }
        job_finish(B, xb, scr, lane);
        if (!hn) break;
        it = itn;
    }
}
__device__ __forceinline__ void convert_pb(const Frame& F, int i, int wi, int nw, int lane) {
    bf16_t* pb = wsp<bf16_t>(F, WS_PB) + (size_t)i * T * PLE;
    for (int row = wi * 8; row < T; row += nw * 8) {
        const float* src = row < TP ? F.in[I_PP] + ((size_t)i * TP + row) * PLE : F.in[I_PS] + ((size_t)i * 512 + (row - TP)) * PLE;
        f32x4 v[8];
#pragma unroll
        for (int k = 0; k < 8; ++k) v[k] = *((const f32x4*)(src + (size_t)k * PLE) + lane);
#pragma unroll
        for (int k = 0; k < 8; ++k) { u32x2 o; o.x = pk2(v[k].x, v[k].y); o.y = pk2(v[k].z, v[k].w); *((u32x2*)(pb + (size_t)(row + k) * PLE) + lane) = o; }
    }
}
__device__ __forceinline__ void p0_prologue(const Frame& F, int part) {
    LAS float* scr = (LAS float*)(F.lds + F.wave * 16384);
    const int tid = ftid(F), lane = tid & 63;
    const int gw = F.vcu * NWAVES + F.wave, NGW = F.G * NWAVES;
    if (part == 0 || part == 1) convert_layer_weights(F, 0, gw, NGW, scr, lane);
    if (F.G != 256) for (int l = 1; l < 4; ++l) convert_layer_weights(F, l, gw, NGW, scr, lane);
    if (part == 0 || part == 2) { convert_pb(F, 0, gw, NGW, lane); if (F.G != 256) for (int l = 1; l < 4; ++l) convert_pb(F, l, gw, NGW, lane); }
    if (part == 0 || part == 3) { bf16_t* kx = wsp<bf16_t>(F, WS_KEXT);
      for (int r4 = gw * 4; r4 < NSEQ * 128; r4 += NGW * 4) {
          const int sq = r4 >> 7, key0 = r4 & 127;
          f32x4 kv[4], vv[4];
#pragma unroll
          for (int k = 0; k < 4; ++k) { kv[k] = *((const f32x4*)(F.in[I_CK] + (size_t)(r4 + k) * 256) + lane); vv[k] = *((const f32x4*)(F.in[I_CV] + (size_t)(r4 + k) * 256) + lane); }
#pragma unroll
          for (int k = 0; k < 4; ++k) {
              u32x2 o; o.x = pk2(kv[k].x, kv[k].y); o.y = pk2(kv[k].z, kv[k].w);
              { const int key = key0 + k, e = 4 * (lane & 15); *(u32x2*)(kx + kxf_off(sq, lane >> 4, key >> 5, key & 31, e & ~7) + (e & 7)) = o; }
              if (key0 >= 4) {
                  *((f32x4*)(F.out + OFF_KS + ((size_t)(sq * 128 + key0 + k - 4)) * 256) + lane) = kv[k];
                  *((f32x4*)(F.out + OFF_VS + ((size_t)(sq * 128 + key0 + k - 4)) * 256) + lane) = vv[k];
              }
          }
      } }
    if (part == 0 || part == 3) { bf16_t* vx = wsp<bf16_t>(F, WS_VEXT);
      for (int it = gw; it < NSEQ * 9; it += NGW) {
          const int sq = it / 9, g = it % 9;
          if (g < 8) {
              f32x4 v[16];
#pragma unroll
              for (int k = 0; k < 16; ++k) v[k] = *((const f32x4*)(F.in[I_CV] + ((size_t)(sq * 128 + 16 * g + k)) * 256) + lane);
#pragma unroll
              for (int dd = 0; dd < 4; ++dd) {
                  float e[16];
#pragma unroll
                  for (int p = 0; p < 16; ++p) { const int key = 8 * ((p >> 2) & 1) + 4 * (p >> 3) + (p & 3); e[p] = v[key][dd]; }
                  u32x4 o0, o1; o0.x = pk2(e[0], e[1]); o0.y = pk2(e[2], e[3]); o0.z = pk2(e[4], e[5]); o0.w = pk2(e[6], e[7]); o1.x = pk2(e[8], e[9]); o1.y = pk2(e[10], e[11]); o1.z = pk2(e[12], e[13]); o1.w = pk2(e[14], e[15]);
                  const int d = 4 * lane + dd, kvh = d >> 6, db = (d >> 5) & 1, dl = d & 31;
                  bf16_t* dst = vx + (size_t)((sq * 4 + kvh) * 5 + (g >> 1)) * 2048;
                  *(u32x4*)(dst + vf_blk(db, g & 1, 0, dl)) = o0; *(u32x4*)(dst + vf_blk(db, g & 1, 1, dl)) = o1;
              }
          } else {
              const u32x4 z = {0u, 0u, 0u, 0u};
#pragma unroll
              for (int kvh = 0; kvh < 4; ++kvh) { bf16_t* dst = vx + (size_t)((sq * 4 + kvh) * 5 + 4) * 2048;
#pragma unroll
                  for (int i = 0; i < 4; ++i) *((u32x4*)dst + i * 64 + lane) = z; }
          }
      } }
    { float* bt = wsp<float>(F, WS_BTAB);
      for (int i = F.vcu * 512 + tid; i < 16 * 128 + 32; i += F.G * 512) {
          if (i < 2048) { const int h = i >> 7, d = i & 127; bt[i] = F.in[I_RELB][t5_bucket(d) * 16 + h] * LOG2E; }
          else bt[i] = F.in[I_SINK][i - 2048] * LOG2E;
      } }
    if (part == 0 || part == 4) poolprep_phase<false>(F, 0, F.in[I_XP], F.in[I_XS]);
}

__device__ __forceinline__ void conv_patch(const Frame& F, int layer, int pm) {
    const float* uh = wsp<float>(F, WS_UH); bf16_t* act = wsp<bf16_t>(F, WS_ACT);
    const float* cw = F.in[I_CONVW] + (size_t)layer * 3 * F2; const float* cb = F.in[I_CONVB] + (size_t)layer * F2;
    const bool hasprev = (pm & 31) != 0;
    const float* up = uh + (size_t)((hasprev ? pm - 1 : pm) * 4) * F2;
    const float* uc = uh + (size_t)(pm * 4) * F2;
    const float pz = hasprev ? 1.0f : 0.0f;
    const int tid = ftid(F);
    float v[6][2][8];
#pragma unroll
    for (int k = 0; k < 6; ++k) {
        const int f = tid + k * NWAVES * 64; const int fc = f < FF ? f : FF - 1;
#pragma unroll
        for (int part = 0; part < 2; ++part) {
            const int col = part * FF + fc;
            v[k][part][0] = up[2 * F2 + col]; v[k][part][1] = up[3 * F2 + col]; v[k][part][2] = uc[col]; v[k][part][3] = uc[F2 + col];
            v[k][part][4] = cw[col]; v[k][part][5] = cw[F2 + col]; v[k][part][6] = cw[2 * F2 + col]; v[k][part][7] = cb[col];
        }
    }
#pragma unroll
    for (int k = 0; k < 6; ++k) {
        const int f = tid + k * NWAVES * 64;
        float c0[2], c1[2];
#pragma unroll
        for (int part = 0; part < 2; ++part) {
            const float um2 = v[k][part][0] * pz, um1 = v[k][part][1] * pz, u0 = v[k][part][2], u1 = v[k][part][3], w0 = v[k][part][4], w1 = v[k][part][5], w2 = v[k][part][6], b = v[k][part][7];
            c0[part] = b + w0 * um2 + w1 * um1 + w2 * u0; c1[part] = b + w0 * um1 + w1 * u0 + w2 * u1;
        }
        if (f < FF) {
            act[((size_t)(pm * 256)) * FF + f] = (bf16_t)(pk2(gelu_tanh(c0[0]) * c0[1], 0.f) & 0xffffu);
            act[((size_t)(pm * 256 + 1)) * FF + f] = (bf16_t)(pk2(gelu_tanh(c1[0]) * c1[1], 0.f) & 0xffffu);
        }
    }
}

__device__ __forceinline__ int crow(int r, int hi) { return (r & 3) + 8 * (r >> 2) + 4 * hi; }
template <bool SAMPLE, bool LK>
__device__ __forceinline__ void attn_wave(const Frame& F, int unit, int j, const LAS float* btab, int dry, const LAS unsigned char* klds, const LAS unsigned char* vlds) {
    const int lane = lane_id(), ql = lane & 31, hh = lane >> 5;
    const bf16_t* Q = wsp<bf16_t>(F, WS_DQ); bf16_t* O = wsp<bf16_t>(F, WS_DQ);
    int h, kvh, qrow, c0, qe; bool first; const bf16_t* Kbase; const bf16_t* Vbase;
    if (!SAMPLE) {
        const int nb = unit >> 6, rem = unit & 63, sub = rem >> 4; h = rem & 15; kvh = h >> 2;
        qrow = nb * 128 + 32 * sub + ql; c0 = sub; qe = 128 + 32 * sub + ql; first = (nb & 63) == 0;
        Kbase = wsp<bf16_t>(F, WS_KB) + ((ptrdiff_t)(kvh * NB32 + 4 * nb - 4)) * 2048;
        Vbase = wsp<bf16_t>(F, WS_VT) + ((ptrdiff_t)(kvh * NB32 + 4 * nb - 4)) * 2048;
    } else {
        const int sq = unit >> 2; kvh = unit & 3; const int g4 = (ql >> 2) & 3, t = ql & 3; h = kvh * 4 + g4;
        qrow = TP + 4 * sq + t; c0 = 0; qe = 128 + t; first = false;
        Kbase = wsp<bf16_t>(F, WS_KEXT) + (size_t)((sq * 4 + kvh) * 5) * 2048;
        Vbase = wsp<bf16_t>(F, WS_VEXT) + (size_t)((sq * 4 + kvh) * 5) * 2048;
    }
    bf16x8 qf[4];
#pragma unroll
    for (int s = 0; s < 4; ++s) qf[s] = *(const bf16x8*)(Q + (size_t)qrow * D + h * 64 + 16 * s + 8 * hh);
    bf16x8 kf[5][4];
#pragma unroll
    for (int ci = 0; ci < 5; ++ci) {
        const int c = c0 + ci, ca = (first && c < 4) ? c + 4 : c;
#pragma unroll
        for (int s = 0; s < 4; ++s) { if (LK) kf[ci][s] = *(const LAS bf16x8*)(klds + ca * 4096 + ((s * 2 + hh) * 32 + ql) * 16); else kf[ci][s] = *(const bf16x8*)(Kbase + (ptrdiff_t)ca * 2048 + ((s * 2 + hh) * 32 + ql) * 8); }
    }
    const float sink2 = btab[2048 + j * 16 + h];
    f32x16 S[5];
#pragma unroll
    for (int ci = 0; ci < 5; ++ci) {
        f32x16 a;
#pragma unroll
        for (int r = 0; r < 16; ++r) a[r] = 0.f;
#pragma unroll
        for (int s = 0; s < 4; ++s) a = __builtin_amdgcn_mfma_f32_32x32x16_bf16(kf[ci][s], qf[s], a, 0, 0, 0);
        S[ci] = a;
    }
    bf16x8 vf[5][2][2];
#pragma unroll
    for (int ci = 0; ci < 5; ++ci) {
        const int c = c0 + ci, ca = (first && c < 4) ? c + 4 : c;
#pragma unroll
        for (int s2 = 0; s2 < 2; ++s2)
#pragma unroll
            for (int db = 0; db < 2; ++db) { if (LK) vf[ci][s2][db] = *(const LAS bf16x8*)(vlds + ca * 4096 + (((db * 2 + s2) * 2 + hh) * 32 + ql) * 16); else vf[ci][s2][db] = *(const bf16x8*)(Vbase + (ptrdiff_t)ca * 2048 + (((db * 2 + s2) * 2 + hh) * 32 + ql) * 8); }
    }
    float mx = sink2;
#pragma unroll
    for (int ci = 0; ci < 5; ++ci) {
        const int c = c0 + ci;
        const bool skip = first && c < 4;
#pragma unroll
        for (int r = 0; r < 16; ++r) {
            const int key = 32 * c + crow(r, hh), d = qe - key;
            const bool valid = (!skip) && d >= 0 && d < 128;
            const int dd = d < 0 ? 0 : (d > 127 ? 127 : d);
            const float v = (S[ci][r] + btab[h * 128 + dd]) + (valid ? 0.f : -INFINITY);
            S[ci][r] = v; mx = fmaxf(mx, v);
        }
    }
    mx = max_x32(mx);
    float l = 0.f;
#pragma unroll
    for (int ci = 0; ci < 5; ++ci)
#pragma unroll
        for (int r = 0; r < 16; ++r) { const float p = __builtin_amdgcn_exp2f(S[ci][r] - mx); S[ci][r] = p; l += p; }
    l = sum_x32(l);
    const float inv = 1.0f / (l + __builtin_amdgcn_exp2f(sink2 - mx));
    f32x16 o[2];
#pragma unroll
    for (int r = 0; r < 16; ++r) { o[0][r] = 0.f; o[1][r] = 0.f; }
#pragma unroll
    for (int ci = 0; ci < 5; ++ci) {
#pragma unroll
        for (int s2 = 0; s2 < 2; ++s2) {
            u32x4 pw; pw.x = pk2(S[ci][8 * s2 + 0], S[ci][8 * s2 + 1]); pw.y = pk2(S[ci][8 * s2 + 2], S[ci][8 * s2 + 3]); pw.z = pk2(S[ci][8 * s2 + 4], S[ci][8 * s2 + 5]); pw.w = pk2(S[ci][8 * s2 + 6], S[ci][8 * s2 + 7]);
            const bf16x8 pf = __builtin_bit_cast(bf16x8, pw);
#pragma unroll
            for (int db = 0; db < 2; ++db) o[db] = __builtin_amdgcn_mfma_f32_32x32x16_bf16(vf[ci][s2][db], pf, o[db], 0, 0, 0);
        }
    }
    if ((!SAMPLE || ql < 16) && !dry) {
#pragma unroll
        for (int db = 0; db < 2; ++db)
#pragma unroll
            for (int g = 0; g < 4; ++g) {
                u32x2 w; w.x = pk2(o[db][4 * g] * inv, o[db][4 * g + 1] * inv); w.y = pk2(o[db][4 * g + 2] * inv, o[db][4 * g + 3] * inv);
                *(u32x2*)(O + (size_t)qrow * D + h * 64 + 32 * db + 8 * g + 4 * hh) = w;
            }
    }
}
__device__ __forceinline__ void attn_phase(const Frame& F, int j, int dry) {
    LAS float* btab = (LAS float*)(F.lds + SCR_OFF);
    const float* bt = wsp<float>(F, WS_BTAB);
    const int tid = ftid(F);
    for (int i = tid; i < 2048 + 32; i += NWAVES * 64) btab[i] = bt[i];
    __syncthreads();
    const LAS unsigned char* klds = F.lds; const LAS unsigned char* vlds = F.lds + 32768;
    const unsigned ldsb = (unsigned)(uintptr_t)F.lds;
    for (int bu = F.vcu; bu < 128 * 4; bu += F.G) {
        const int nb = bu >> 2, kvh = bu & 3; const bool first = (nb & 63) == 0;
        const char* kg = (const char*)(wsp<bf16_t>(F, WS_KB) + ((ptrdiff_t)(kvh * NB32 + 4 * nb - 4)) * 2048);
        const char* vg = (const char*)(wsp<bf16_t>(F, WS_VT) + ((ptrdiff_t)(kvh * NB32 + 4 * nb - 4)) * 2048);
#pragma unroll
        for (int i = 0; i < 4; ++i) {
            if (!(first && i < 2)) {
                glds16(kg + i * 8192, (unsigned)tid * 16u, (unsigned)__builtin_amdgcn_readfirstlane((int)(ldsb + i * 8192 + F.wave * 1024)));
                glds16(vg + i * 8192, (unsigned)tid * 16u, (unsigned)__builtin_amdgcn_readfirstlane((int)(ldsb + 32768 + i * 8192 + F.wave * 1024)));
            }
        }
        VM_WAIT(); __syncthreads();
#pragma unroll 1
        for (int r = 0; r < 2; ++r) {
            const int sub = F.wave & 3, h = kvh * 4 + (F.wave >> 2) * 2 + r;
            attn_wave<false, true>(F, nb * 64 + sub * 16 + h, j, btab, dry, klds, vlds);
        }
        __syncthreads();
    }
    const int gw = F.vcu * NWAVES + F.wave, NGW = F.G * NWAVES;
    for (int u = gw; u < NSEQ * 4; u += NGW) attn_wave<true, false>(F, u, j, btab, dry, klds, vlds);
}

#define PHASE_FN __device__ __forceinline__
struct PhaseCtx { const float* const* in; float* out; unsigned char* ws; int wave, vcu, G, bx, layer, kind, dry; };
__device__ __forceinline__ Frame make_frame(const PhaseCtx& c) {
    extern __shared__ __attribute__((aligned(16))) unsigned char lds[];
    Frame F; F.lds = (LAS unsigned char*)lds; F.wave = c.wave; F.vcu = c.vcu; F.G = c.G; F.in = c.in; F.out = c.out; F.ws = c.ws; return F;
}
PHASE_FN void phase_p0(PhaseCtx c) { const Frame F = make_frame(c); p0_prologue(F, c.dry); }
PHASE_FN void phase_pool(PhaseCtx c) { const Frame F = make_frame(c); const bf16_t* hb1 = wsp<bf16_t>(F, WS_HB1); poolprep_phase<true>(F, c.layer, hb1, hb1 + (size_t)TP * D); }
PHASE_FN void phase_res(PhaseCtx c) {
    const Frame F = make_frame(c); const int layer = c.layer, kind = c.kind, bx = c.bx;
    LAS unsigned char* ebuf = F.lds + SCR_OFF + 8192;
    pg8::Gemm g;
    const Bases BS{F.in, F.out, F.ws};
    EpiRes E; E.B = BS; E.src = (kind == 1) ? 2 : ((kind == 0 && layer == 0) ? 0 : 1); E.dry = c.dry;
    if (kind == 0) { bf16_t* dq = wsp<bf16_t>(F, WS_DQ); g = pg8::Gemm{dq, wsp<bf16_t>(F, WS_WPOOL) + (size_t)layer * D * 256, D, 256, 256, 256, dq + (size_t)TP * D}; }
    else if (kind == 1) { bf16_t* act = wsp<bf16_t>(F, WS_ACT); g = pg8::Gemm{act, wsp<bf16_t>(F, WS_WDN) + (size_t)layer * D * FF, FF, FF, FF, 0, act + (size_t)TP * FF};
        { pg8::StaticOrder S; S.init(TP, D, F.G, bx); pg8::Unit u; for (int i = 0; S.next(i, u); ++i) conv_patch(F, layer, u.pm); }
        VM_WAIT(); __syncthreads(); }
    else { bf16_t* dq = wsp<bf16_t>(F, WS_DQ); g = pg8::Gemm{dq, wsp<bf16_t>(F, WS_WO) + (size_t)(layer - 2) * D * D, D, D, D, 0, dq + (size_t)TP * D}; }
    pg8::gemm_phase<EpiRes, true>(F.lds, ebuf, ftid(F), g, TP, D, F.G, bx, E);
}
PHASE_FN void phase_pp(PhaseCtx c, int G_, int c_) {
    const Frame F = make_frame(c); const int layer = c.layer;
    LAS unsigned char* ebuf = F.lds + SCR_OFF + 8192;
    const bf16_t* pb = wsp<bf16_t>(F, WS_PB) + (size_t)layer * T * PLE;
    const pg8::Gemm g2{pb, wsp<bf16_t>(F, WS_WP) + (size_t)layer * D * PLE, PLE, PLE, PLE, 0, pb + (size_t)TP * PLE};
    const EpiBf16 E2{Bases{F.in, F.out, F.ws}};
    pg8::gemm_phase<EpiBf16, true>(F.lds, ebuf, ftid(F), g2, TP, D, G_, c_, E2);
}
PHASE_FN void phase_up(PhaseCtx c) {
    const Frame F = make_frame(c); const int layer = c.layer;
    bf16_t* hb0 = wsp<bf16_t>(F, WS_HB0);
    const pg8::Gemm g{hb0, wsp<bf16_t>(F, WS_WUP) + (size_t)layer * F2 * D, D, D, D, 0, hb0};
    EpiUp E; E.B = Bases{F.in, F.out, F.ws}; E.layer = layer; E.X = (LAS float*)(F.lds + SCR_OFF); E.dry = c.dry;
    pg8::gemm_phase<EpiUp, false, true>(F.lds, F.lds + SCR_OFF + 8192, ftid(F), g, T, F2, F.G, c.bx, E);
    const int n6 = (T / 256) * (F2 / 256) - 5 * F.G;
    if (layer < 3 && !c.dry && F.G == 256 && c.bx >= n6) {
        const int lane = lane_id();
        int z_ = 0; asm volatile("" : "+s"(z_));
        Frame F2 = F; F2.in = F.in + z_; F2.ws = F.ws + z_; F2.out = F.out + z_;
        convert_layer_weights(F2, layer + 1 + z_, (c.bx - n6) * NWAVES + F.wave, (F.G - n6) * NWAVES, (LAS float*)(F.lds + F.wave * 16384), lane);
        convert_pb(F2, layer + 1 + z_, (c.bx - n6) * NWAVES + F.wave, (F.G - n6) * NWAVES, lane);
    }
}
PHASE_FN void phase_ple(PhaseCtx c) {
    const Frame F = make_frame(c); const int layer = c.layer;
    bf16_t* hb0 = wsp<bf16_t>(F, WS_HB0);
    const pg8::Gemm g{hb0, wsp<bf16_t>(F, WS_WG) + (size_t)layer * D * D, D, D, D, 0, hb0 + (size_t)TP * D};
    const EpiPle E{Bases{F.in, F.out, F.ws}, (layer == 1 || layer == 2) ? 1 : 0, (layer == 3) ? 1 : 0, c.dry};
    pg8::gemm_phase<EpiPle, true>(F.lds, F.lds + SCR_OFF + 8192, ftid(F), g, TP, D, F.G, c.bx, E);
}
PHASE_FN void phase_q(PhaseCtx c) {
    const Frame F = make_frame(c); const int jq = c.layer - 2;
    bf16_t* hb1 = wsp<bf16_t>(F, WS_HB1);
    const pg8::Gemm g{hb1, wsp<bf16_t>(F, WS_WQK) + (size_t)(jq ? 1280 : 0) * D, D, D, D, 0, hb1 + (size_t)TP * D};
    const EpiQ E{Bases{F.in, F.out, F.ws}, jq, (LAS float*)(F.lds + SCR_OFF + 12288)};
    pg8::gemm_phase<EpiQ, true>(F.lds, F.lds + SCR_OFF + 8192, ftid(F), g, TP, D, F.G, c.bx, E);
}
PHASE_FN void phase_k(PhaseCtx c) {
    const Frame F = make_frame(c);
    bf16_t* hb1 = wsp<bf16_t>(F, WS_HB1);
    const pg8::Gemm g{hb1, wsp<bf16_t>(F, WS_WQK) + (size_t)1024 * D, D, D, D, 0, hb1};
    const EpiK E{Bases{F.in, F.out, F.ws}};
    pg8::gemm_phase<EpiK, false>(F.lds, F.lds + SCR_OFF + 8192, ftid(F), g, T, 256, F.G, c.bx, E);
}
PHASE_FN void phase_vt(PhaseCtx c) {
    const Frame F = make_frame(c);
    bf16_t* hb1 = wsp<bf16_t>(F, WS_HB1);
    const pg8::Gemm g2{wsp<bf16_t>(F, WS_WV), hb1, D, D, D, 0, hb1};
    const EpiVt E2{Bases{F.in, F.out, F.ws}};
    pg8::gemm_phase<EpiVt, false>(F.lds, F.lds + SCR_OFF + 8192, ftid(F), g2, 256, T, F.G, c.bx - 66, E2);
}
PHASE_FN void phase_attn(PhaseCtx c) { const Frame F = make_frame(c); attn_phase(F, c.layer - 2, c.dry); }

__global__ void __launch_bounds__(NWAVES * 64, 2) yoco_fwd(Args args) {
    extern __shared__ __attribute__((aligned(16))) unsigned char lds[];
    LAS unsigned char* ldsp = (LAS unsigned char*)lds;
    const int wave_s = __builtin_amdgcn_readfirstlane((int)threadIdx.x >> 6);
    PhaseCtx c; c.in = args.in; c.out = args.out; c.ws = args.ws; c.wave = wave_s; c.G = gridDim.x; c.bx = (int)blockIdx.x;
    { const int bx = blockIdx.x; c.vcu = (c.G % 8 == 0) ? (bx % 8) * (c.G / 8) + bx / 8 : bx; }
    volatile LAS unsigned* MISC = (volatile LAS unsigned*)(ldsp + MISC_OFF);
    for (int u = wave_s * 64 + lane_id(); u < (SCR_OFF - RING_BYTES) / 4; u += NWAVES * 64) ((LAS unsigned*)(ldsp + RING_BYTES))[u] = 0u;
    __syncthreads();
    unsigned* ctl = (unsigned*)(args.ws + WS_CTL);
    XcdBarrier bar; bar.bar = ctl + CW_BAR; bar.x = 0; bar.st = nullptr;
    const bool use_bar = (args.ph_hi - args.ph_lo) > 1;
    if (use_bar) bar = xcd_barrier_post(ctl + CW_BAR, MISC + 8, wave_s * 64 + lane_id());
    for (int ph = args.ph_lo; ph < args.ph_hi; ++ph) {
        const unsigned pe = (unsigned)__builtin_amdgcn_readfirstlane((int)args.prog[ph]);
        const int type = (int)(pe & 15u);
        c.layer = (int)((pe >> 4) & 15u); c.kind = (int)((pe >> 8) & 15u); c.dry = (int)((pe >> 12) & 7u);
        if (type == 0) phase_p0(c);
        else if (type == 4) phase_pool(c);
        else if (type == 1) phase_res(c);
        else if (type == 2) phase_up(c);
        else if (type == 3) phase_ple(c);
        else if (type == 5) { phase_q(c); if (c.layer == 2) { phase_k(c); phase_vt(c); } }
        else if (type == 6) phase_attn(c);
        { int ppg = 0, ppc = 0;
          if (type == 1 && c.kind == 1 && (c.layer < 2 || c.G != 256)) { ppg = c.G; ppc = c.bx; }
          else if (c.G == 256 && type == 5 && c.layer == 2) { ppg = 120; ppc = c.bx - 136; }
          else if (c.G == 256 && type == 2 && c.layer == 3) { ppg = 80; ppc = c.bx - 176; }
          if (ppg) phase_pp(c, ppg, ppc); }
        if (ph + 1 < args.ph_hi) xcd_barrier(bar, wave_s * 64 + lane_id());
    }
}

extern "C" void kernel_launch(void* const* d_in, const int* in_sizes, int n_in, void* d_out, int out_size, void* d_ws, size_t ws_size, hipStream_t stream) {
    static int grid = 0;
    if (grid == 0) {
        if (n_in != N_IN || (size_t)out_size != OUT_TOTAL || ws_size < WS_END) { fprintf(stderr, "kernel_launch: unexpected shapes: n_in %d out %d ws %zu (need %zu); nothing launched\n", n_in, out_size, ws_size, (size_t)WS_END); grid = -1; return; }
        int dev = 0, cus = 0, per_cu = 0;
        if (hipGetDevice(&dev) != hipSuccess || hipDeviceGetAttribute(&cus, hipDeviceAttributeMultiprocessorCount, dev) != hipSuccess) { fprintf(stderr, "kernel_launch: device query failed\n"); grid = -1; return; }
        if (hipFuncSetAttribute((const void*)yoco_fwd, hipFuncAttributeMaxDynamicSharedMemorySize, LDS_BYTES) != hipSuccess) { fprintf(stderr, "kernel_launch: hipFuncSetAttribute failed\n"); grid = -1; return; }
        if (hipOccupancyMaxActiveBlocksPerMultiprocessor(&per_cu, (const void*)yoco_fwd, NWAVES * 64, LDS_BYTES) != hipSuccess || per_cu < 1) fprintf(stderr, "kernel_launch: occupancy query reports %d blocks per CU\n", per_cu);
        (void)hipGetLastError();
        grid = cus;
    }
    if (grid < 0) return;
    if (hipMemsetAsync((char*)d_ws + WS_CTL, 0, CTL_ZERO_BYTES, stream) != hipSuccess) { fprintf(stderr, "kernel_launch: memset failed\n"); return; }
    Args a{};
    for (int i = 0; i < N_IN; ++i) a.in[i] = (const float*)d_in[i];
    a.out = (float*)d_out; a.ws = (unsigned char*)d_ws;
    int np = 0;
    auto add = [&](int type, int layer, int kind) {
#if PROBE_REP_TYPE >= 0
        if (type == PROBE_REP_TYPE) for (int r = 0; r < PROBE_REPS; ++r) a.prog[np++] = (unsigned)(type | layer << 4 | kind << 8 | PROBE_DRY << 12);
#endif
        a.prog[np++] = (unsigned)(type | layer << 4 | kind << 8);
#if PROBE_REP_TYPE == 7
        for (int r = 0; r < PROBE_REPS; ++r) a.prog[np++] = 7u;
#endif
    };
    add(0, 0, 0);
    for (int l = 0; l < 4; ++l) {
        if (l == 1) add(4, 1, 0);
        if (l < 2) add(1, l, 0); else { add(5, l, 0); add(6, l, 0); add(1, l, 2); }
        add(2, l, 0); add(1, l, 1); add(3, l, 0);
    }
#if MK_N_LAUNCHES == 1
    a.ph_lo = 0; a.ph_hi = np; a.li = 0;
    hipLaunchKernelGGL(yoco_fwd, dim3(grid), dim3(NWAVES * 64), LDS_BYTES, stream, a);
#else
    for (int p = 0; p < np; ++p) { a.ph_lo = p; a.ph_hi = p + 1; a.li = p; hipLaunchKernelGGL(yoco_fwd, dim3(grid), dim3(NWAVES * 64), LDS_BYTES, stream, a); }
#endif
    const hipError_t le = hipPeekAtLastError();
    if (le != hipSuccess) fprintf(stderr, "kernel_launch: launch failed: %s\n", hipGetErrorName(le));
}
```

Measured before the change: 2.016 ms.

## Rebalance up-projection tail scheduling and overlap layer-3 PLE projection earlier

Splits the layer up-projection GEMM into a custom tile order with a separate sample-only tail so idle workgroups can start layer-3 per-layer-embedding conversion and projection GEMM tiles earlier, using a new workspace buffer for the layer-3 projection. Also templatizes several epilogues on dry/last/write flags, stores row sums of squares directly, moves pooling-state writes out of the hot loop, uses nontemporal loads for weight conversions and a fast reciprocal. Aims to fill idle CUs in phase tails and trim epilogue branching, at the cost of more complex hard-coded scheduling tied to a 256-CU grid.

```diff
diff --git a/kernel.hip b/kernel.hip
--- a/kernel.hip
+++ b/kernel.hip
@@ -38,7 +38,7 @@
 constexpr size_t WS_WUP = 2 * MiB, WS_WDN = 46 * MiB, WS_WG = 68 * MiB, WS_WP = 76 * MiB, WS_WQK = 78 * MiB, WS_WV = 83 * MiB, WS_WO = 84 * MiB, WS_WPOOL = 88 * MiB;
 constexpr size_t WS_PB = 89 * MiB, WS_PPJ = 122 * MiB, WS_HB0 = 155 * MiB, WS_SSQA = 188 * MiB, WS_SSQB = 190 * MiB, WS_SSQEA = WS_SSQA + 3 * MiB / 2, WS_SSQEB = WS_SSQB + 3 * MiB / 2;
 constexpr size_t WS_ACT = 192 * MiB, WS_DQ = WS_ACT, WS_HB1 = WS_ACT + 33 * MiB;
-constexpr size_t WS_KB = 283 * MiB, WS_VT = 292 * MiB, WS_KEXT = 301 * MiB, WS_VEXT = 311 * MiB, WS_UH = 321 * MiB, WS_END = 327 * MiB;
+constexpr size_t WS_KB = 283 * MiB, WS_VT = 292 * MiB, WS_KEXT = 301 * MiB, WS_VEXT = 311 * MiB, WS_UH = 321 * MiB, WS_PPJ3 = 327 * MiB, WS_END = 360 * MiB;
 constexpr int KEXT_ROWS = 160;
 constexpr int NB32 = T / 32;
 __device__ __forceinline__ size_t kf_off(int kvh, int blk, int key, int e0) { return ((size_t)(kvh * NB32 + blk) * 2048) + (((e0 >> 4) * 2 + ((e0 >> 3) & 1)) * 32 + key) * 8; }
@@ -131,19 +131,30 @@
 struct Gemm { const bf16_t* A; const bf16_t* Bt; int lda, ldb, K, a_pn; const bf16_t* AE; };
 
 struct StaticOrder {
-    int nM, nN, nwg, G, c;
-    __device__ __forceinline__ void init(int M, int N, int G_, int c_) { nM = M / BM; nN = N / BM; nwg = nM * nN; G = G_; c = c_; }
+    int nM, nN, nwg, G, c, mode, lim;
+    __device__ __forceinline__ void init(int M, int N, int G_, int c_) { nM = M / BM; nN = N / BM; nwg = nM * nN; G = G_; c = c_; mode = 0; lim = nwg; }
+    __device__ __forceinline__ void init_up(int c_, int part) { nM = 64; nN = 22; nwg = 64 * 22; G = 256; c = c_; mode = part; lim = nwg; }
     __device__ __forceinline__ bool next(int i, Unit& u) const {
-        const int L = __builtin_amdgcn_readfirstlane(i * G + c); if (L < 0 || L >= nwg) return false;
+        int L;
+        if (mode == 0) { L = __builtin_amdgcn_readfirstlane(i * G + c); if (L < 0 || L >= lim) return false; }
+        else if (mode == 2) { if (i != 0 || c < 212) return false; const int s_ = __builtin_amdgcn_readfirstlane(c - 212); u.pm = 64 + s_ / 22; u.pn = s_ % 22; return true; }
+        else {
+            if (i < 4) L = i * 256 + c;
+            else if (i == 4 && c < 212) L = 1024 + c;
+            else if (i == 5 && c < 172) L = 1236 + c;
+            else return false;
+            L = __builtin_amdgcn_readfirstlane(L);
+        }
         int wgid = L; { const int q = nwg / NXCD, r = nwg % NXCD, xcd = wgid % NXCD, off = wgid / NXCD; wgid = (xcd < r ? xcd * (q + 1) : r * (q + 1) + (xcd - r) * q) + off; }
         const int nig = WGM * nN, gid = wgid / nig, fm = gid * WGM, gsz = (nM - fm) < WGM ? (nM - fm) : WGM;
         u.pm = __builtin_amdgcn_readfirstlane(fm + ((wgid % nig) % gsz)); u.pn = __builtin_amdgcn_readfirstlane((wgid % nig) / gsz); return true;
     }
 };
 
-template <class Epi, bool ER, bool PA = false>
-__device__ __forceinline__ void gemm_phase(LAS unsigned char* lds, LAS unsigned char* ebuf, const int tid, const Gemm g, const int M_, const int N_, const int G_, const int c_, const Epi& E) {
-    StaticOrder S; S.init(M_, N_, G_, c_);
+template <class Epi, bool ER, bool PA = false, int UPPART = 0>
+__device__ __forceinline__ void gemm_phase(LAS unsigned char* lds, LAS unsigned char* ebuf, const int tid, const Gemm g, const int M_, const int N_, const int G_, const int c_, const Epi& E, const int lim_ = 0x7fffffff) {
+    StaticOrder S; S.init(M_, N_, G_, c_); if (lim_ < S.lim) S.lim = lim_;
+    if constexpr (UPPART != 0) S.init_up(c_, UPPART);
     const int wid = __builtin_amdgcn_readfirstlane(tid >> 6), lane = tid & 63, wr = wid >> 2, wc = wid & 3, fr = lane & 15, fq = lane >> 4;
     const int K = g.K, nt = K / BK;
     unsigned voffA, voffB;
@@ -272,13 +283,12 @@
 struct EpiRes {
     static constexpr bool SSQL = false;
     Bases B; int src; int dry;
-    template <bool F32, int NB>
+    template <bool F32, int NB, bool dry>
     __device__ __forceinline__ void run(f32x4 (&acc)[2][2][4][2], f32x4 (&accE)[2], const Unit& u, int wr, int wc, int fr, int fq, const GAS void* rin_p, const GAS void* rin_s, GAS bf16_t* hb, GAS float* ssq, GAS float* ssqE) const {
         const int colb = u.pn * 256 + wc * 32 + 8 * fq;
         const int row0 = u.pm * 256 + wr * 64 + fr;
         const int sr = u.pm * 8 + (fr & 7), colE = colb + wr * 128;
         f32x4 e0, e1; ld_res8(rin_s, F32, (size_t)sr * D + colE, e0, e1);
-        float sg[8];
 #pragma unroll
         for (int b0 = 0; b0 < 8; b0 += NB) {
             f32x4 rf[F32 ? NB : 1][4]; u32x4 rb[F32 ? 1 : NB][2];
@@ -309,16 +319,9 @@
                     s += (v0.x * v0.x + v0.y * v0.y) + (v0.z * v0.z + v0.w * v0.w) + (v1.x * v1.x + v1.y * v1.y) + (v1.z * v1.z + v1.w * v1.w);
                 }
                 s = sum_x16(s); s = sum_x32(s);
-                sg[g] = s;
+                if (!dry) ssq[(size_t)row * 16 + u.pn * 4 + wc] = s;
             }
             CFENCE();
-        }
-        if (!dry) {
-#pragma unroll
-            for (int ai = 0; ai < 2; ++ai) {
-                const float v = fq == 0 ? sg[4 * ai] : (fq == 1 ? sg[4 * ai + 1] : (fq == 2 ? sg[4 * ai + 2] : sg[4 * ai + 3]));
-                ssq[(size_t)(row0 + ai * 128 + fq * 16) * 16 + u.pn * 4 + wc] = v;
-            }
         }
         {
             const f32x4 v0 = accE[0] + e0, v1 = accE[1] + e1;
@@ -337,16 +340,17 @@
         const GAS void* rin_p = f32src ? (const GAS void*)in_[I_XP] : (const GAS void*)(ws_ + (src == 1 ? WS_HB1 : WS_HB0));
         const GAS void* rin_s = f32src ? (const GAS void*)in_[I_XS] : (const GAS void*)((const GAS bf16_t*)rin_p + (size_t)TP * D);
         GAS bf16_t* hb = (GAS bf16_t*)(ws_ + WS_HB0); GAS float* ssq = (GAS float*)(ws_ + WS_SSQA); GAS float* ssqE = (GAS float*)(ws_ + WS_SSQEA);
-        if (f32src) run<true, 2>(acc, accE, u, wr, wc, fr, fq, rin_p, rin_s, hb, ssq, ssqE);
-        else run<false, 4>(acc, accE, u, wr, wc, fr, fq, rin_p, rin_s, hb, ssq, ssqE);
+        if (dry) { if (f32src) run<true, 2, true>(acc, accE, u, wr, wc, fr, fq, rin_p, rin_s, hb, ssq, ssqE); else run<false, 4, true>(acc, accE, u, wr, wc, fr, fq, rin_p, rin_s, hb, ssq, ssqE); }
+        else if (f32src) run<true, 2, false>(acc, accE, u, wr, wc, fr, fq, rin_p, rin_s, hb, ssq, ssqE);
+        else run<false, 4, false>(acc, accE, u, wr, wc, fr, fq, rin_p, rin_s, hb, ssq, ssqE);
     }
 };
 struct EpiBf16 {
     static constexpr bool SSQL = false;
-    Bases B;
+    Bases B; int buf;
     __device__ __forceinline__ void operator()(f32x4 (&acc)[2][2][4][2], f32x4 (&accE)[2], const Unit& u, int wr, int wc, int fr, int fq) const {
         EPI_BASES(B);
-        GAS bf16_t* O = (GAS bf16_t*)(ws_ + WS_PPJ); constexpr int ldc = D;
+        GAS bf16_t* O = (GAS bf16_t*)(ws_ + (buf ? WS_PPJ3 : WS_PPJ)); constexpr int ldc = D;
         const int colb = u.pn * 256 + wc * 32 + 8 * fq;
 #pragma unroll
         for (int ai = 0; ai < 2; ++ai)
@@ -371,8 +375,15 @@
     static constexpr bool SSQL = false;
     Bases B; int write_hb; int last; int dry;
     __device__ __forceinline__ void operator()(f32x4 (&acc)[2][2][4][2], f32x4 (&accE)[2], const Unit& u, int wr, int wc, int fr, int fq) const {
+        if (dry) run<false, false, true>(acc, accE, u, wr, wc, fr, fq);
+        else if (last) run<true, false, false>(acc, accE, u, wr, wc, fr, fq);
+        else if (write_hb) run<false, true, false>(acc, accE, u, wr, wc, fr, fq);
+        else run<false, false, false>(acc, accE, u, wr, wc, fr, fq);
+    }
+    template <bool last, bool write_hb, bool dry>
+    __device__ __forceinline__ void run(f32x4 (&acc)[2][2][4][2], f32x4 (&accE)[2], const Unit& u, int wr, int wc, int fr, int fq) const {
         EPI_BASES(B);
-        const GAS float* ssq = (const GAS float*)(ws_ + WS_SSQA); const GAS bf16_t* pp = (const GAS bf16_t*)(ws_ + WS_PPJ); const GAS bf16_t* hin = (const GAS bf16_t*)(ws_ + WS_HB0); GAS bf16_t* hb1 = (GAS bf16_t*)(ws_ + WS_HB1); GAS float* y = out_;
+        const GAS float* ssq = (const GAS float*)(ws_ + WS_SSQA); const GAS bf16_t* pp = (const GAS bf16_t*)(ws_ + (last ? WS_PPJ3 : WS_PPJ)); const GAS bf16_t* hin = (const GAS bf16_t*)(ws_ + WS_HB0); GAS bf16_t* hb1 = (GAS bf16_t*)(ws_ + WS_HB1); GAS float* y = out_;
         GAS float* ssq_out = (GAS float*)(ws_ + WS_SSQB); const GAS float* ssqE = (const GAS float*)(ws_ + WS_SSQEA); GAS float* ssqE_out = (GAS float*)(ws_ + WS_SSQEB);
         const int colb = u.pn * 256 + wc * 32 + 8 * fq;
         const int row0 = u.pm * 256 + wr * 64 + fr;
@@ -412,7 +423,7 @@
                 }
                 if (write_hb && !dry) {
                     s = sum_x16(s); s = sum_x32(s);
-                    if (fq == 0) ssq_out[(size_t)row * 16 + u.pn * 4 + wc] = s;
+                    ssq_out[(size_t)row * 16 + u.pn * 4 + wc] = s;
                 }
             }
             CFENCE();
@@ -600,7 +611,8 @@
         }
     }
 };
-struct EpiUp {
+template <bool SAMPLE_ONLY, bool ANY>
+struct EpiUpT {
     static constexpr bool SSQL = true;
     Bases B; int layer; LAS float* X; int dry;
     __device__ __forceinline__ const float* ssq_panel(int pm) const { return (const float*)(B.ws + WS_SSQA) + (size_t)pm * 256 * 16; }
@@ -610,7 +622,7 @@
         const GAS float* ssq = (const GAS float*)(ws_ + WS_SSQA); const GAS float* ssqE = (const GAS float*)(ws_ + WS_SSQEA);
         const GAS float* cw = (const GAS float*)in_[I_CONVW] + (size_t)layer * 3 * F2; const GAS float* cb = (const GAS float*)in_[I_CONVB] + (size_t)layer * F2; const GAS float* st_in = (const GAS float*)in_[I_SCONV] + (size_t)layer * NSEQ * 2 * F2;
         GAS bf16_t* act = (GAS bf16_t*)(ws_ + WS_ACT); GAS float* uh = (GAS float*)(ws_ + WS_UH); GAS float* st_p = out_ + OFF_SCP + (size_t)layer * 2 * 2 * F2; GAS float* st_s = out_ + OFF_SCS + (size_t)layer * NSEQ * 2 * F2;
-        const bool sample = u.pm >= 64;
+        const bool sample = ANY ? (u.pm >= 64) : SAMPLE_ONLY;
         const int f0 = u.pn * 128 + wc * 32 + 8 * fq;
         const int rbase = u.pm * 256 + wr * 64 + 4 * fr;
         const LAS float* SSQL_ = (const LAS float*)((LAS unsigned char*)X - SCR_OFF + SSQL_OFF);
@@ -699,10 +711,9 @@
                     if (!sample) {
                         const bool has = !(ai == 0 && wr == 0);
                         const int swr = (ai == 0) ? 0 : (wr == 0 ? 1 : 0), sai = (ai == 1 && wr == 1) ? 1 : 0;
-                        if (has && fr == 0) {
-                            const LAS float* x = X + ((((swr * 4 + wc) * 2 + sai) * 2 + bj) * 2) * 32 + fq * 8 + 4 * n;
-                            V2 = *(const LAS f32x4*)x; V3 = *(const LAS f32x4*)(x + 32);
-                        }
+                        const LAS float* x = X + ((((swr * 4 + wc) * 2 + sai) * 2 + bj) * 2) * 32 + fq * 8 + 4 * n;
+                        const f32x4 t2 = *(const LAS f32x4*)x, t3 = *(const LAS f32x4*)(x + 32);
+                        V2 = has ? t2 : V2; V3 = has ? t3 : V3;
                     } else {
                         const GAS float* sp = st_in + ((size_t)((sq0 + 32 * ai) * 2)) * F2 + colc;
                         V2 = *(const GAS f32x4*)sp; V3 = *(const GAS f32x4*)(sp + F2);
@@ -732,8 +743,7 @@
                 const int row = rbase + ai * 128 + m;
                 const f32x4 a0 = acc[ai][0][m][0] * acc[ai][1][m][0], a1 = acc[ai][0][m][1] * acc[ai][1][m][1];
                 u32x4 w; w.x = pk2(a0.x, a0.y); w.y = pk2(a0.z, a0.w); w.z = pk2(a1.x, a1.y); w.w = pk2(a1.z, a1.w);
-                const bool skip = (!sample) && ai == 0 && wr == 0 && m < 2 && fr == 0;
-                if (!skip) *(GAS u32x4*)(act + (size_t)row * FF + f0) = w;
+                *(GAS u32x4*)(act + (size_t)row * FF + f0) = w;
                 SFENCE();
             }
         __builtin_amdgcn_s_barrier();
@@ -818,7 +828,7 @@
     x.k0v = (f32x4){1.f, 1.f, 1.f, 1.f}; x.k1v = (f32x4){1.f, 1.f, 1.f, 1.f};
     if (j.ks) { x.k0v = *(const f32x4*)(j.ks + j.k0 + 8 * c); x.k1v = *(const f32x4*)(j.ks + j.k0 + 8 * c + 4); }
 #pragma unroll
-    for (int i = 0; i < 32; ++i) x.v[i] = j.W[(size_t)(j.k0 + 2 * i + (lane >> 5)) * j.ldw + j.n0 + nn];
+    for (int i = 0; i < 32; ++i) x.v[i] = __builtin_nontemporal_load(j.W + (size_t)(j.k0 + 2 * i + (lane >> 5)) * j.ldw + j.n0 + nn);
 }
 __device__ __forceinline__ void job_finish(const WJob& j, const WVals& x, LAS float* scr, int lane) {
     const int nn = lane & 31;
@@ -857,11 +867,8 @@
         const float rs = rsL[k]; const float x0 = v[kk].x * rs * g0, x1 = v[kk].y * rs * g1;
         S0 += x0 - r0[(kk - W) & 15]; r0[kk] = x0; S1 += x1 - r1[(kk - W) & 15]; r1[kk] = x1;
         if (OUT) {
-            const int cnt = (t + 1 < W) ? t + 1 : W; const float inv = 1.0f / (float)cnt;
+            const int cnt = (t + 1 < W) ? t + 1 : W; const float inv = __builtin_amdgcn_rcpf((float)cnt);
             *(unsigned*)(Dq + ((size_t)(b * SEQ + t)) * D + c0) = pk2(S0 * inv - x0, S1 * inv - x1);
-            if (t >= SEQ - 15) {
-                const f32x2 xv = ld2<BF>(hsrc, ((size_t)(b * SEQ + t)) * D + c0);
-                f32x2 o = {xv.x * rs * g0, xv.y * rs * g1}; *(f32x2*)(st_out + ((size_t)(b * 15 + t - (SEQ - 15))) * D + c0) = o; }
         }
     }
 }
@@ -950,6 +957,15 @@
         else if (g == 1) pool_cols_prompt<4, BF>(hp, b, t0, rsL, gm, Dq, stp, tid, F.lds);
         else if (g == 2) pool_cols_prompt<8, BF>(hp, b, t0, rsL, gm, Dq, stp, tid, F.lds);
         else pool_cols_prompt<16, BF>(hp, b, t0, rsL, gm, Dq, stp, tid, F.lds);
+        if (t0 + 64 == SEQ) {
+            const int c0 = 2 * tid; const float g0 = gm[c0], g1 = gm[c0 + 1];
+#pragma unroll
+            for (int r = 0; r < 15; ++r) {
+                const int t = SEQ - 15 + r; const float rs = rsL[t - t0 + 16];
+                const f32x2 xv = ld2<BF>(hp, ((size_t)(b * SEQ + t)) * D + c0);
+                f32x2 o = {xv.x * rs * g0, xv.y * rs * g1}; *(f32x2*)(stp + ((size_t)(b * 15 + r)) * D + c0) = o;
+            }
+        }
         __syncthreads();
     }
     for (int sq = F.vcu; sq < NSEQ; sq += F.G) {
@@ -984,32 +1000,39 @@
     if (r < I_KV) return make_job(F.in[I_WK], D, 256, wsp<bf16_t>(F, WS_WQK) + (size_t)1024 * D, D, F.in[I_KVN], nullptr, 2, r); r -= I_KV;
     return make_job(F.in[I_WV], D, 256, wsp<bf16_t>(F, WS_WV), D, F.in[I_KVN], nullptr, 0, r);
 }
-__device__ __forceinline__ void convert_layer_weights(const Frame& F, int l, int wi, int nw, LAS float* scr, int lane) {
+__device__ __forceinline__ void convert_layer_weights(const Frame& F, int l, int wi, int nw, LAS float* scr, int lane, int lo = 0, int hi = 1024) {
     constexpr int I_UP = 16 * 176, I_DN = 44 * 32, I_G = 16 * 32, I_PJ = 4 * 32, I_Q = 16 * 32, I_KV = 16 * 8, I_O = 16 * 32, I_PL = 4 * 8;
     const int n_common = I_UP + I_DN + I_G + I_PJ;
     const int n_items = n_common + (l < 2 ? 4 * I_PL : I_Q + I_O + (l == 2 ? 2 * I_KV : 0));
-    int it = wi; if (it >= n_items) return;
+    const int it_end = (int)((long long)n_items * hi / 1024);
+    int it = (int)((long long)n_items * lo / 1024) + wi; if (it >= it_end) return;
     WJob A = layer_job(F, l, it), B = A; WVals xa, xb;
     job_load(A, lane, xa);
     for (;;) {
-        int itn = it + nw; bool hn = itn < n_items;
+        int itn = it + nw; bool hn = itn < it_end;
         if (hn) { B = layer_job(F, l, itn); job_load(B, lane, xb); }
         job_finish(A, xa, scr, lane);
         if (!hn) break;
-        it = itn; itn = it + nw; hn = itn < n_items;
+        it = itn; itn = it + nw; hn = itn < it_end;
         if (hn) { A = layer_job(F, l, itn); job_load(A, lane, xa); }
         job_finish(B, xb, scr, lane);
         if (!hn) break;
         it = itn;
     }
 }
-__device__ __forceinline__ void convert_pb(const Frame& F, int i, int wi, int nw, int lane) {
+__device__ __forceinline__ void convert_wp(const Frame& F, int l, int wi, int nw, LAS float* scr, int lane, int lo = 0, int hi = 1024) {
+    for (int it = 128 * lo / 1024 + wi; it < 128 * hi / 1024; it += nw) {
+        const WJob j = make_job(F.in[I_WPJ] + (size_t)l * PLE * D, PLE, D, wsp<bf16_t>(F, WS_WP) + (size_t)l * D * PLE, PLE, nullptr, nullptr, 0, it);
+        WVals x; job_load(j, lane, x); job_finish(j, x, scr, lane);
+    }
+}
+__device__ __forceinline__ void convert_pb(const Frame& F, int i, int wi, int nw, int lane, int lo = 0, int hi = 1024) {
     bf16_t* pb = wsp<bf16_t>(F, WS_PB) + (size_t)i * T * PLE;
-    for (int row = wi * 8; row < T; row += nw * 8) {
+    for (int row = ((T / 8) * lo / 1024 + wi) * 8; row < ((T / 8) * hi / 1024) * 8; row += nw * 8) {
         const float* src = row < TP ? F.in[I_PP] + ((size_t)i * TP + row) * PLE : F.in[I_PS] + ((size_t)i * 512 + (row - TP)) * PLE;
         f32x4 v[8];
 #pragma unroll
-        for (int k = 0; k < 8; ++k) v[k] = *((const f32x4*)(src + (size_t)k * PLE) + lane);
+        for (int k = 0; k < 8; ++k) v[k] = __builtin_nontemporal_load((const f32x4*)(src + (size_t)k * PLE) + lane);
 #pragma unroll
         for (int k = 0; k < 8; ++k) { u32x2 o; o.x = pk2(v[k].x, v[k].y); o.y = pk2(v[k].z, v[k].w); *((u32x2*)(pb + (size_t)(row + k) * PLE) + lane) = o; }
     }
@@ -1026,7 +1049,7 @@
           const int sq = r4 >> 7, key0 = r4 & 127;
           f32x4 kv[4], vv[4];
 #pragma unroll
-          for (int k = 0; k < 4; ++k) { kv[k] = *((const f32x4*)(F.in[I_CK] + (size_t)(r4 + k) * 256) + lane); vv[k] = *((const f32x4*)(F.in[I_CV] + (size_t)(r4 + k) * 256) + lane); }
+          for (int k = 0; k < 4; ++k) { kv[k] = __builtin_nontemporal_load((const f32x4*)(F.in[I_CK] + (size_t)(r4 + k) * 256) + lane); vv[k] = *((const f32x4*)(F.in[I_CV] + (size_t)(r4 + k) * 256) + lane); }
 #pragma unroll
           for (int k = 0; k < 4; ++k) {
               u32x2 o; o.x = pk2(kv[k].x, kv[k].y); o.y = pk2(kv[k].z, kv[k].w);
@@ -1224,8 +1247,7 @@
         }
         __syncthreads();
     }
-    const int gw = F.vcu * NWAVES + F.wave, NGW = F.G * NWAVES;
-    for (int u = gw; u < NSEQ * 4; u += NGW) attn_wave<true, false>(F, u, j, btab, dry, klds, vlds);
+    for (int u = F.wave * F.G + F.vcu; u < NSEQ * 4; u += F.G * NWAVES) attn_wave<true, false>(F, u, j, btab, dry, klds, vlds);
 }
 
 #define PHASE_FN __device__ __forceinline__
@@ -1249,27 +1271,40 @@
     else { bf16_t* dq = wsp<bf16_t>(F, WS_DQ); g = pg8::Gemm{dq, wsp<bf16_t>(F, WS_WO) + (size_t)(layer - 2) * D * D, D, D, D, 0, dq + (size_t)TP * D}; }
     pg8::gemm_phase<EpiRes, true>(F.lds, ebuf, ftid(F), g, TP, D, F.G, bx, E);
 }
-PHASE_FN void phase_pp(PhaseCtx c, int G_, int c_) {
-    const Frame F = make_frame(c); const int layer = c.layer;
+PHASE_FN void phase_pp(PhaseCtx c, int layer, int G_, int c_, int lim_) {
+    const Frame F = make_frame(c);
     LAS unsigned char* ebuf = F.lds + SCR_OFF + 8192;
     const bf16_t* pb = wsp<bf16_t>(F, WS_PB) + (size_t)layer * T * PLE;
     const pg8::Gemm g2{pb, wsp<bf16_t>(F, WS_WP) + (size_t)layer * D * PLE, PLE, PLE, PLE, 0, pb + (size_t)TP * PLE};
-    const EpiBf16 E2{Bases{F.in, F.out, F.ws}};
-    pg8::gemm_phase<EpiBf16, true>(F.lds, ebuf, ftid(F), g2, TP, D, G_, c_, E2);
+    const EpiBf16 E2{Bases{F.in, F.out, F.ws}, layer == 3 ? 1 : 0};
+    pg8::gemm_phase<EpiBf16, true>(F.lds, ebuf, ftid(F), g2, TP, D, G_, c_, E2, lim_);
 }
 PHASE_FN void phase_up(PhaseCtx c) {
     const Frame F = make_frame(c); const int layer = c.layer;
     bf16_t* hb0 = wsp<bf16_t>(F, WS_HB0);
     const pg8::Gemm g{hb0, wsp<bf16_t>(F, WS_WUP) + (size_t)layer * F2 * D, D, D, D, 0, hb0};
-    EpiUp E; E.B = Bases{F.in, F.out, F.ws}; E.layer = layer; E.X = (LAS float*)(F.lds + SCR_OFF); E.dry = c.dry;
-    pg8::gemm_phase<EpiUp, false, true>(F.lds, F.lds + SCR_OFF + 8192, ftid(F), g, T, F2, F.G, c.bx, E);
+    if (F.G == 256) {
+        EpiUpT<false, false> E; E.B = Bases{F.in, F.out, F.ws}; E.layer = layer; E.X = (LAS float*)(F.lds + SCR_OFF); E.dry = c.dry;
+        pg8::gemm_phase<EpiUpT<false, false>, false, true, 1>(F.lds, F.lds + SCR_OFF + 8192, ftid(F), g, T, F2, F.G, c.bx, E);
+        EpiUpT<true, false> Es; Es.B = Bases{F.in, F.out, F.ws}; Es.layer = layer; Es.X = (LAS float*)(F.lds + SCR_OFF); Es.dry = c.dry;
+        pg8::gemm_phase<EpiUpT<true, false>, false, true, 2>(F.lds, F.lds + SCR_OFF + 8192, ftid(F), g, T, F2, F.G, c.bx, Es);
+    } else {
+        EpiUpT<false, true> E; E.B = Bases{F.in, F.out, F.ws}; E.layer = layer; E.X = (LAS float*)(F.lds + SCR_OFF); E.dry = c.dry;
+        pg8::gemm_phase<EpiUpT<false, true>, false, true>(F.lds, F.lds + SCR_OFF + 8192, ftid(F), g, T, F2, F.G, c.bx, E);
+    }
     const int n6 = (T / 256) * (F2 / 256) - 5 * F.G;
     if (layer < 3 && !c.dry && F.G == 256 && c.bx >= n6) {
         const int lane = lane_id();
         int z_ = 0; asm volatile("" : "+s"(z_));
         Frame F2 = F; F2.in = F.in + z_; F2.ws = F.ws + z_; F2.out = F.out + z_;
-        convert_layer_weights(F2, layer + 1 + z_, (c.bx - n6) * NWAVES + F.wave, (F.G - n6) * NWAVES, (LAS float*)(F.lds + F.wave * 16384), lane);
-        convert_pb(F2, layer + 1 + z_, (c.bx - n6) * NWAVES + F.wave, (F.G - n6) * NWAVES, lane);
+        const bool ga = c.bx < 212; const int wi = (ga ? (c.bx - n6) : (c.bx - 212)) * NWAVES + F.wave, nw = (ga ? 40 : 44) * NWAVES, lo = ga ? 0 : 620, hi = ga ? 620 : 1024;
+        LAS float* scr = (LAS float*)(F.lds + F.wave * 16384);
+        convert_layer_weights(F2, layer + 1 + z_, wi, nw, scr, lane, lo, hi);
+        if (layer != 2) convert_pb(F2, layer + 1 + z_, wi, nw, lane, lo, hi);
+        if (layer == 1) {
+            convert_pb(F2, 3 + z_, wi, nw, lane, lo, hi);
+            convert_wp(F2, 3 + z_, wi, nw, scr, lane, lo, hi);
+        }
     }
 }
 PHASE_FN void phase_ple(PhaseCtx c) {
@@ -1326,11 +1361,16 @@
         else if (type == 3) phase_ple(c);
         else if (type == 5) { phase_q(c); if (c.layer == 2) { phase_k(c); phase_vt(c); } }
         else if (type == 6) phase_attn(c);
-        { int ppg = 0, ppc = 0;
-          if (type == 1 && c.kind == 1 && (c.layer < 2 || c.G != 256)) { ppg = c.G; ppc = c.bx; }
-          else if (c.G == 256 && type == 5 && c.layer == 2) { ppg = 120; ppc = c.bx - 136; }
-          else if (c.G == 256 && type == 2 && c.layer == 3) { ppg = 80; ppc = c.bx - 176; }
-          if (ppg) phase_pp(c, ppg, ppc); }
+        { int npp = 0, lay0 = c.layer, g0 = 0, c0 = 0, lim0 = 0x7fffffff, lay1 = 3, g1 = 0, c1 = 0, lim1 = 0;
+          constexpr int ONE = 1 << 20;
+          if (type == 1 && c.kind == 1 && (c.layer < 2 || c.G != 256)) { npp = 1; g0 = c.G; c0 = c.bx; }
+          else if (c.G == 256 && type == 5 && c.layer == 2) { npp = 2; g0 = 120; c0 = c.bx - 136;
+                                                               g1 = ONE; c1 = c.bx - 152; lim1 = 104; }
+          else if (c.G == 256 && type == 2 && c.layer == 3) { npp = 1; lay0 = 3;
+              if (c.bx < 212) { g0 = 40; c0 = c.bx >= 172 ? 104 + (c.bx - 172) : -ONE; lim0 = 224; }
+              else { g0 = ONE; c0 = 224 + (c.bx - 212); lim0 = 256; } }
+#pragma nounroll
+          for (int k = 0; k < npp; ++k) phase_pp(c, k ? lay1 : lay0, k ? g1 : g0, k ? c1 : c0, k ? lim1 : lim0); }
         if (ph + 1 < args.ph_hi) xcd_barrier(bar, wave_s * 64 + lane_id());
     }
 }
```

Measured after the change: 1.951 ms (median of 3 runs). 1.03x faster.
